# Performance work log

Hardware: AMD Instinct MI355X
Metric: run time of the kernel (lower is better)

## Reference

```python
"""Hybrid parallel-head-group decoder layer (Hymba-style integration).

One trunk layer: pre-RMSNorm -> one combined input projection whose columns are
partitioned among three head groups that read the same normalised input:
  A) MoBA block-sparse causal attention (8 heads x 128, blocks of 256 keys,
     per-query top-3 fully-past blocks chosen by q . mean(k) plus own block),
  B) multi-scale causal pooling mixer (4 channel groups x 128, trailing windows
     2/4/8/16, mean minus token, per-group linear map, per-channel scale),
  C) cross-attention into 256 memory tokens (4 heads x 128).
Each branch is gated by SiLU(gate) of its own width (Mamba-style widening),
outputs are concatenated over head groups and sent through one output
projection, added to the residual stream; final RMSNorm. NoPE throughout.

Inputs:  x (BATCH, SEQ, D_MODEL), mem (BATCH, 256, D_MODEL), per-layer weights.
Output:  (BATCH, SEQ, D_MODEL).
"""
import jax, jax.numpy as jnp
from jax import lax
import numpy as np

D_MODEL = 2048
BATCH = 2
SEQ = 8192
DEPTH = 1

MEM_LEN = 256
HEAD_DIM = 128
D_MIX = D_MODEL
N_MOBA_HEADS = D_MIX // 2 // HEAD_DIM
MOBA_WIDTH = N_MOBA_HEADS * HEAD_DIM
N_MEM_HEADS = 4
MEM_WIDTH = N_MEM_HEADS * HEAD_DIM
POOL_WIDTH = D_MIX - MOBA_WIDTH - MEM_WIDTH
POOL_WINDOWS = (2, 4, 8, 16)
N_POOL_GROUPS = len(POOL_WINDOWS)
POOL_GROUP_DIM = POOL_WIDTH // N_POOL_GROUPS
MOBA_BLOCK = 256
MOBA_TOPK = 3
QUERY_CHUNK = 32
EPS = 1e-6
IN_SIZES = (MOBA_WIDTH, MOBA_WIDTH, MOBA_WIDTH, MOBA_WIDTH,
            POOL_WIDTH, POOL_WIDTH,
            MEM_WIDTH, MEM_WIDTH)
D_IN = sum(IN_SIZES)
IN_OFFSETS = [int(o) for o in np.cumsum(IN_SIZES)[:-1]]


def rmsnorm(x, g):
    xf = x.astype(jnp.float32)
    y = xf * lax.rsqrt(jnp.mean(xf * xf, axis=-1, keepdims=True) + EPS)
    return (y * g.astype(jnp.float32)).astype(x.dtype)


def moba_attention(q, k, v):
    """q, k, v: (B, S, H, Dh) -> (B, S, H, Dh). Causal MoBA with NoPE."""
    B, S, H, Dh = q.shape
    nb = -(-S // MOBA_BLOCK)
    s_pad = nb * MOBA_BLOCK
    pad = ((0, 0), (0, 0), (0, s_pad - S), (0, 0))
    q = jnp.pad(q.transpose(0, 2, 1, 3), pad)
    k = jnp.pad(k.transpose(0, 2, 1, 3), pad)
    v = jnp.pad(v.transpose(0, 2, 1, 3), pad)
    k_blk = k.reshape(B, H, nb, MOBA_BLOCK, Dh)
    v_blk = v.reshape(B, H, nb, MOBA_BLOCK, Dh)
    k_mean = jnp.mean(k_blk.astype(jnp.float32), axis=3)
    n_chunks = s_pad // QUERY_CHUNK
    q_chunks = q.reshape(B, H, n_chunks, QUERY_CHUNK, Dh).transpose(2, 0, 1, 3, 4)
    topk = min(MOBA_TOPK, nb - 1)
    scale = Dh ** -0.5
    b_ix = jnp.arange(B)[:, None, None, None]
    h_ix = jnp.arange(H)[None, :, None, None]
    blk_ids = jnp.arange(nb)

    def chunk(args):
        qc, c = args
        start = c * QUERY_CHUNK
        blk = start // MOBA_BLOCK
        qpos = start + jnp.arange(QUERY_CHUNK)
        kpos = blk * MOBA_BLOCK + jnp.arange(MOBA_BLOCK)
        k_own = lax.dynamic_index_in_dim(k_blk, blk, axis=2, keepdims=False)
        v_own = lax.dynamic_index_in_dim(v_blk, blk, axis=2, keepdims=False)
        s_own = jnp.einsum('bhqd,bhkd->bhqk', qc, k_own).astype(jnp.float32) * scale
        s_own = jnp.where(kpos[None, :] <= qpos[:, None], s_own, -jnp.inf)
        if topk == 0:
            p = jax.nn.softmax(s_own, axis=-1).astype(v.dtype)
            return jnp.einsum('bhqk,bhkd->bhqd', p, v_own)
        gate = jnp.einsum('bhqd,bhnd->bhqn', qc.astype(jnp.float32), k_mean)
        gate = jnp.where(blk_ids < blk, gate, -jnp.inf)
        _, idx = lax.top_k(gate, topk)
        valid = idx < blk
        k_sel = k_blk[b_ix, h_ix, idx]
        v_sel = v_blk[b_ix, h_ix, idx]
        s_sel = jnp.einsum('bhqd,bhqnkd->bhqnk', qc, k_sel).astype(jnp.float32) * scale
        s_sel = jnp.where(valid[..., None], s_sel, -jnp.inf)
        s_sel = s_sel.reshape(B, H, QUERY_CHUNK, topk * MOBA_BLOCK)
        p = jax.nn.softmax(jnp.concatenate([s_sel, s_own], axis=-1), axis=-1).astype(v.dtype)
        p_sel = p[..., :topk * MOBA_BLOCK].reshape(B, H, QUERY_CHUNK, topk, MOBA_BLOCK)
        p_own = p[..., topk * MOBA_BLOCK:]
        return (jnp.einsum('bhqnk,bhqnkd->bhqd', p_sel, v_sel)
                + jnp.einsum('bhqk,bhkd->bhqd', p_own, v_own))

    out = lax.map(chunk, (q_chunks, jnp.arange(n_chunks)))
    out = out.transpose(1, 0, 3, 2, 4).reshape(B, s_pad, H, Dh)
    return out[:, :S]


def multiscale_pool(u, w_pool, pool_scale):
    """u: (B, S, POOL_WIDTH). Causal trailing-window means minus token, per-group linear, per-channel scale."""
    B, S, _ = u.shape
    uf = u.astype(jnp.float32)
    cs = jnp.cumsum(uf, axis=1)
    t = jnp.arange(S)
    outs = []
    for g, w in enumerate(POOL_WINDOWS):
        csg = cs[..., g * POOL_GROUP_DIM:(g + 1) * POOL_GROUP_DIM]
        prev = jnp.pad(csg, ((0, 0), (w, 0), (0, 0)))[:, :S]
        cnt = jnp.minimum(t + 1, w).astype(jnp.float32)[None, :, None]
        outs.append((csg - prev) / cnt)
    pooled = jnp.stack(outs, axis=2) - uf.reshape(B, S, N_POOL_GROUPS, POOL_GROUP_DIM)
    mixed = jnp.einsum('bsgc,gcd->bsgd', pooled.astype(u.dtype), w_pool)
    return mixed.reshape(B, S, POOL_WIDTH) * pool_scale


def memory_attention(q, mem_k, mem_v):
    """q: (B,S,Hm,Dh); mem_k, mem_v: (B,M,Hm,Dh) -> (B,S,Hm,Dh)."""
    s = jnp.einsum('bshd,bmhd->bhsm', q, mem_k).astype(jnp.float32) * (HEAD_DIM ** -0.5)
    p = jax.nn.softmax(s, axis=-1).astype(mem_v.dtype)
    return jnp.einsum('bhsm,bmhd->bshd', p, mem_v)


def hybrid_layer(x, mem, norm_g, mem_norm_g, w_in, w_mem_kv, w_pool, pool_scale, w_out):
    B, S, _ = x.shape
    h = rmsnorm(x, norm_g)
    z = h @ w_in
    q_a, k_a, v_a, g_a, u_p, g_p, q_m, g_m = jnp.split(z, IN_OFFSETS, axis=-1)
    hd = (B, S, N_MOBA_HEADS, HEAD_DIM)
    y_a = moba_attention(q_a.reshape(hd), k_a.reshape(hd), v_a.reshape(hd))
    y_a = y_a.reshape(B, S, MOBA_WIDTH) * jax.nn.silu(g_a)
    y_p = multiscale_pool(u_p, w_pool, pool_scale) * jax.nn.silu(g_p)
    mem_h = rmsnorm(mem, mem_norm_g)
    mk, mv = jnp.split(mem_h @ w_mem_kv, 2, axis=-1)
    M = mem.shape[1]
    y_m = memory_attention(q_m.reshape(B, S, N_MEM_HEADS, HEAD_DIM),
                           mk.reshape(B, M, N_MEM_HEADS, HEAD_DIM),
                           mv.reshape(B, M, N_MEM_HEADS, HEAD_DIM))
    y_m = y_m.reshape(B, S, MEM_WIDTH) * jax.nn.silu(g_m)
    y = jnp.concatenate([y_a, y_p, y_m], axis=-1) @ w_out
    return x + y


def setup_inputs(seed: int = 0) -> dict:
    key = jax.random.key(seed)
    ks = jax.random.split(key, 11)
    f32 = jnp.float32
    x = jax.random.normal(ks[0], (BATCH, SEQ, D_MODEL), f32)
    mem = jax.random.normal(ks[1], (BATCH, MEM_LEN, D_MODEL), f32)
    norm_g = 1.0 + 0.02 * jax.random.normal(ks[2], (DEPTH, D_MODEL), f32)
    mem_norm_g = 1.0 + 0.02 * jax.random.normal(ks[3], (DEPTH, D_MODEL), f32)
    w_in = jax.random.normal(ks[4], (DEPTH, D_MODEL, D_IN), f32) * D_MODEL ** -0.5
    w_mem_kv = jax.random.normal(ks[5], (DEPTH, D_MODEL, 2 * MEM_WIDTH), f32) * D_MODEL ** -0.5
    w_pool = jax.random.normal(ks[6], (DEPTH, N_POOL_GROUPS, POOL_GROUP_DIM, POOL_GROUP_DIM), f32) * POOL_GROUP_DIM ** -0.5
    pool_scale = 1.0 + 0.1 * jax.random.normal(ks[7], (DEPTH, POOL_WIDTH), f32)
    w_out = jax.random.normal(ks[8], (DEPTH, D_MIX, D_MODEL), f32) * D_MIX ** -0.5
    final_norm_g = 1.0 + 0.02 * jax.random.normal(ks[9], (D_MODEL,), f32)
    return {"x": x, "mem": mem, "norm_g": norm_g, "mem_norm_g": mem_norm_g,
            "w_in": w_in, "w_mem_kv": w_mem_kv, "w_pool": w_pool,
            "pool_scale": pool_scale, "w_out": w_out, "final_norm_g": final_norm_g}


def reference(x, mem, norm_g, mem_norm_g, w_in, w_mem_kv, w_pool, pool_scale, w_out, final_norm_g):
    for l in range(DEPTH):
        x = hybrid_layer(x, mem, norm_g[l], mem_norm_g[l], w_in[l], w_mem_kv[l],
                         w_pool[l], pool_scale[l], w_out[l])
    return rmsnorm(x, final_norm_g)
```

## Files before the change

### kernel.hip

```cpp
#include <hip/hip_runtime.h>
#include <hip/hip_cooperative_groups.h>
#include <cstdio>
#include <cstdint>
namespace cg = cooperative_groups;
namespace pg8 {
#define PG8_LAS __attribute__((address_space(3)))
typedef unsigned short bf16_t;
typedef short bf16x8 __attribute__((ext_vector_type(8)));
typedef float f32x4 __attribute__((ext_vector_type(4)));
typedef unsigned u32x4 __attribute__((ext_vector_type(4)));
constexpr int BM = 256, BK = 64, HALF = 128, HTB = HALF * BK * 2  , STAGE_BYTES = 8 * HTB, NXCD = 8, WGM = 8;

__host__ __device__ __forceinline__ int lds_byte(int r, int c) { const int st = (r >> 4) * 2 + (c >> 5), rr = r & 15, cc = c & 31, ob = rr * 64 + cc * 2; return st * 1024 + (ob ^ (((ob >> 9) & 1) << 5)); }
__host__ __device__ __forceinline__ void stage_rc(int b, int& R, int& C) { const int st = b / 1024, sb = b % 1024, swz = sb ^ (((sb >> 9) & 1) << 5); R = (st >> 1) * 16 + swz / 64; C = (st & 1) * 32 + (swz % 64) / 2; }
__host__ __device__ __forceinline__ int perm32(int rho) { const int n = rho >> 4, i = rho & 15; return 8 * (i >> 2) + 4 * n + (i & 3); }

struct Unit { int pm, pn; };
struct Gemm { const bf16_t* A; const bf16_t* Bt; int M, N, K; };

struct StaticOrder {
    int nM, nN, nwg, G, c;
    __host__ __device__ void init(int M, int N, int G_, int c_) { nM = M / BM; nN = N / BM; nwg = nM * nN; G = G_; c = c_; }
    __host__ __device__ bool next(int i, Unit& u) const {
        const long L = (long)i * G + c; if (L >= nwg) return false;
        int wgid = (int)L; { const int q = nwg / NXCD, r = nwg % NXCD, xcd = wgid % NXCD, off = wgid / NXCD; wgid = (xcd < r ? xcd * (q + 1) : r * (q + 1) + (xcd - r) * q) + off; }
        const int nig = WGM * nN, gid = wgid / nig, fm = gid * WGM, gsz = (nM - fm) < WGM ? (nM - fm) : WGM;
        u.pm = fm + ((wgid % nig) % gsz); u.pn = (wgid % nig) / gsz; return true;
    }
    __device__ __forceinline__ void a_ready(const Unit&) const {}
    __device__ __forceinline__ void done(const Unit&) const {}
};

__device__ __forceinline__ unsigned cvt_pk_bf16(float lo, float hi) { unsigned r; asm volatile("v_cvt_pk_bf16_f32 %0, %1, %2" : "=v"(r) : "v"(lo), "v"(hi)); return r; }
typedef float f32x2 __attribute__((ext_vector_type(2)));
__device__ __forceinline__ f32x2 gelu_pk(f32x2 v) {
    const f32x2 av = __builtin_elementwise_abs(v), d = av * 0.2316418882f + 1.0f;
    f32x2 t; t.x = __builtin_amdgcn_rcpf(d.x); t.y = __builtin_amdgcn_rcpf(d.y);
    f32x2 q = t * 0.5307027145f + (-0.7265760135f); q = q * t + 0.7107068705f; q = q * t + (-0.142248368f); q = q * t + 0.127414796f; q = q * t;
    const f32x2 s = (v * v) * (-0.72134752044f);
    f32x2 e; e.x = __builtin_amdgcn_exp2f(s.x); e.y = __builtin_amdgcn_exp2f(s.y);
    const f32x2 m = v * (q * e), r = v - m;
    f32x2 o; o.x = v.x < 0.f ? m.x : r.x; o.y = v.y < 0.f ? m.y : r.y; return o;
}

template <int ACT  > struct EpiBf16 {
    static constexpr bool PERM = true, AFTER_DRAIN = false; static_assert(ACT == 0 || ACT == 1, "EpiBf16: ACT is 0 (none) or 1 (gelu_pk)");
    bf16_t* O; int ldc; const float* bias; int split_cols; size_t split_stride; float scale0;
    __device__ __forceinline__ void operator()(const f32x4 (&acc)[2][2][4][2], const Unit& u, int wr, int wc, int fr, int fq) const {
        const int row0 = u.pm * BM + wr * 64 + fr; int colt = u.pn * BM; bf16_t* base = O;
        float sc = 1.f; if (split_cols) { const int t = colt / split_cols; base += (size_t)t * split_stride; colt -= t * split_cols; if (t == 0) sc = scale0; }
        const int col0 = colt + wc * 32 + 8 * fq, bcol0 = u.pn * BM + wc * 32 + 8 * fq;
        f32x4 bv[2][2];
#pragma unroll
        for (int bj = 0; bj < 2; ++bj)
#pragma unroll
            for (int n = 0; n < 2; ++n) bv[bj][n] = bias ? *(const f32x4*)(bias + bcol0 + bj * HALF + 4 * n) : (f32x4){0.f, 0.f, 0.f, 0.f};
#pragma unroll
        for (int ai = 0; ai < 2; ++ai)
#pragma unroll
            for (int m = 0; m < 4; ++m) { bf16_t* rowp = base + (size_t)(row0 + ai * HALF + m * 16) * ldc + col0;
#pragma unroll
                for (int bj = 0; bj < 2; ++bj) { f32x4 v0 = acc[ai][bj][m][0] + bv[bj][0], v1 = acc[ai][bj][m][1] + bv[bj][1];
                    if (ACT == 1) { f32x2 a = gelu_pk((f32x2){v0[0], v0[1]}), b = gelu_pk((f32x2){v0[2], v0[3]}), c = gelu_pk((f32x2){v1[0], v1[1]}), d = gelu_pk((f32x2){v1[2], v1[3]});
                        v0 = (f32x4){a.x, a.y, b.x, b.y}; v1 = (f32x4){c.x, c.y, d.x, d.y}; }
                    v0 = v0 * sc; v1 = v1 * sc; u32x4 w; w.x = cvt_pk_bf16(v0[0], v0[1]); w.y = cvt_pk_bf16(v0[2], v0[3]); w.z = cvt_pk_bf16(v1[0], v1[1]); w.w = cvt_pk_bf16(v1[2], v1[3]);
                    *(u32x4*)(rowp + bj * HALF) = w; } }
    }
};
template <class Epi, class Sched, bool ALIGN_EPI = false, bool SP2 = false>
__device__ __forceinline__ void gemm_phase(PG8_LAS unsigned char* lds, const Gemm g, const Sched& S, const Epi& E) {
    int tid_ = threadIdx.x; asm volatile("" : "+v"(tid_));
    const int tid = tid_, wid = __builtin_amdgcn_readfirstlane(tid >> 6), lane = tid & 63, wr = wid >> 2, wc = wid & 3, fr = lane & 15, fq = lane >> 4;
    const int K = g.K, nt = K / BK;
    unsigned voffA[2], voffB[2];
#pragma unroll
    for (int i = 0; i < 2; ++i) { int R, C; stage_rc(tid * 16 + i * 8192, R, C); const int Rb = Epi::PERM ? ((R & ~31) + perm32(R & 31)) : R;
        voffA[i] = (unsigned)(R * K + C) * 2u; voffB[i] = (unsigned)(Rb * K + C) * 2u; }
    const size_t kstep = (size_t)(BK * 2);
    const size_t hstep = (size_t)HALF * K * 2;
    const size_t tstep = 2 * hstep;
    const unsigned ldsw = (unsigned)wid * 1024u;
    const int aoff = lds_byte(wr * 64 + fr, fq * 8), boff = lds_byte(wc * 32 + fr, fq * 8);
#define PG8_SA(b, h) (((b) * 2 + (h)) * HTB)
#define PG8_SB(b, h) ((4 + (b) * 2 + (h)) * HTB)
#define PG8_STAGE(bufoff, gbase, voff) do { _Pragma("unroll") for (int _i = 0; _i < 2; ++_i) \
        __builtin_amdgcn_global_load_lds((const unsigned*)((const char*)(gbase) + (voff)[_i]), (PG8_LAS unsigned*)(lds + (bufoff) + ldsw + _i * 8192), 16, 0, 0); } while (0)
#define PG8_LDA(dst, b, h) do { _Pragma("unroll") for (int m = 0; m < 4; ++m) _Pragma("unroll") for (int k = 0; k < 2; ++k) dst[m][k] = *(const PG8_LAS bf16x8*)(lds + PG8_SA(b, h) + aoff + m * 2048 + k * 1024); } while (0)
#define PG8_LDB(dst, b, h) do { _Pragma("unroll") for (int n = 0; n < 2; ++n) _Pragma("unroll") for (int k = 0; k < 2; ++k) dst[n][k] = *(const PG8_LAS bf16x8*)(lds + PG8_SB(b, h) + boff + n * 2048 + k * 1024); } while (0)
#define PG8_MMA(ai, bj, At, Bt) do { __builtin_amdgcn_s_setprio(1); _Pragma("unroll") for (int m = 0; m < 4; ++m) _Pragma("unroll") for (int n = 0; n < 2; ++n) _Pragma("unroll") for (int k = 0; k < 2; ++k) \
        acc[ai][bj][m][n] = __builtin_amdgcn_mfma_f32_16x16x32_bf16(Bt[n][k], At[m][k], acc[ai][bj][m][n], 0, 0, 0); __builtin_amdgcn_s_setprio(0); } while (0)
#define PG8_WAIT_V(n) asm volatile("s_waitcnt vmcnt(" #n ")" ::: "memory")
#define PG8_WAIT_L(n) asm volatile("s_waitcnt lgkmcnt(" #n ")" ::: "memory")
#define PG8_BAR __builtin_amdgcn_s_barrier()
#define PG8_SCHED __builtin_amdgcn_sched_barrier(0)
    Unit cur, nxt; int ui = 0;
    if (!S.next(0, cur)) return;
    f32x4 acc[2][2][4][2];
#pragma unroll
    for (int a = 0; a < 2; ++a)
#pragma unroll
        for (int b = 0; b < 2; ++b)
#pragma unroll
            for (int m = 0; m < 4; ++m)
#pragma unroll
                for (int n = 0; n < 2; ++n) acc[a][b][m][n] = (f32x4){0.f, 0.f, 0.f, 0.f};
    bf16x8 At[4][2], B0[2][2], B1[2][2];
    const char* cA = (const char*)g.A + (size_t)cur.pm * tstep; const char* cB = (const char*)g.Bt + (size_t)cur.pn * tstep;
    S.a_ready(cur);
    if constexpr (SP2) {
        PG8_STAGE(PG8_SB(0, 0), cB, voffB); PG8_STAGE(PG8_SB(0, 1), cB + hstep, voffB); PG8_STAGE(PG8_SA(0, 0), cA, voffA); PG8_STAGE(PG8_SA(0, 1), cA + hstep, voffA);
        if (wr == 1) PG8_BAR;
        PG8_WAIT_V(2); PG8_BAR;
        PG8_STAGE(PG8_SB(1, 0), cB + kstep, voffB); PG8_STAGE(PG8_SA(1, 0), cA + kstep, voffA); PG8_STAGE(PG8_SB(1, 1), cB + hstep + kstep, voffB);
        PG8_WAIT_V(6); PG8_BAR;
    } else {
        PG8_STAGE(PG8_SB(0, 0), cB, voffB); PG8_STAGE(PG8_SA(0, 0), cA, voffA); PG8_STAGE(PG8_SB(0, 1), cB + hstep, voffB); PG8_STAGE(PG8_SA(0, 1), cA + hstep, voffA);
        if (wr == 1) PG8_BAR;
        PG8_WAIT_V(4); PG8_BAR;
        PG8_STAGE(PG8_SB(1, 0), cB + kstep, voffB); PG8_STAGE(PG8_SA(1, 0), cA + kstep, voffA); PG8_STAGE(PG8_SB(1, 1), cB + hstep + kstep, voffB);
        PG8_WAIT_V(6); PG8_BAR;
    }
    for (;;) {
        const bool has_next = S.next(ui + 1, nxt);
        const char* nA = has_next ? (const char*)g.A + (size_t)nxt.pm * tstep : cA; const char* nB = has_next ? (const char*)g.Bt + (size_t)nxt.pn * tstep : cB;
        for (int t = 0; t < nt; t += 2) {
            const bool last = (t == nt - 2);
            const char* a1 = cA + (size_t)(t + 1) * kstep;
            const char* a2 = last ? nA : cA + (size_t)(t + 2) * kstep; const char* b2 = last ? nB : cB + (size_t)(t + 2) * kstep;
            const char* a3 = a2 + kstep; const char* b3 = b2 + kstep;
            if (last && has_next) S.a_ready(nxt);
            if constexpr (SP2) {
            PG8_LDB(B0, 0, 0); PG8_LDB(B1, 0, 1); PG8_SCHED; PG8_LDA(At, 0, 0); PG8_STAGE(PG8_SA(1, 1), a1 + hstep, voffA);
            PG8_WAIT_V(8); PG8_WAIT_L(0); PG8_BAR; PG8_MMA(0, 0, At, B0); PG8_MMA(0, 1, At, B1); PG8_BAR; PG8_SCHED;
            PG8_LDA(At, 0, 1); PG8_STAGE(PG8_SB(0, 0), b2, voffB); PG8_STAGE(PG8_SB(0, 1), b2 + hstep, voffB); PG8_STAGE(PG8_SA(0, 0), a2, voffA);
            PG8_WAIT_V(8); PG8_WAIT_L(0); PG8_BAR; PG8_MMA(1, 0, At, B0); PG8_MMA(1, 1, At, B1); PG8_BAR; PG8_SCHED;
            PG8_LDB(B0, 1, 0); PG8_LDB(B1, 1, 1); PG8_SCHED; PG8_LDA(At, 1, 0); PG8_STAGE(PG8_SA(0, 1), a2 + hstep, voffA);
            PG8_WAIT_V(8); PG8_WAIT_L(0); PG8_BAR; PG8_MMA(0, 0, At, B0); PG8_MMA(0, 1, At, B1); PG8_BAR; PG8_SCHED;
            PG8_LDA(At, 1, 1); PG8_STAGE(PG8_SB(1, 0), b3, voffB); PG8_STAGE(PG8_SB(1, 1), b3 + hstep, voffB); PG8_STAGE(PG8_SA(1, 0), a3, voffA);
            PG8_WAIT_V(8); PG8_WAIT_L(0); PG8_BAR; PG8_MMA(1, 0, At, B0); PG8_MMA(1, 1, At, B1); PG8_BAR; PG8_SCHED;
            } else {
            PG8_LDB(B0, 0, 0); PG8_SCHED; PG8_LDA(At, 0, 0); PG8_STAGE(PG8_SA(1, 1), a1 + hstep, voffA);
            PG8_WAIT_L(8); PG8_BAR; PG8_WAIT_L(0); PG8_MMA(0, 0, At, B0); PG8_BAR; PG8_SCHED;
            PG8_LDB(B1, 0, 1); PG8_STAGE(PG8_SB(0, 0), b2, voffB);
            PG8_BAR; PG8_WAIT_L(0); PG8_MMA(0, 1, At, B1); PG8_BAR;
            PG8_LDA(At, 0, 1); PG8_STAGE(PG8_SA(0, 0), a2, voffA);
            PG8_BAR; PG8_WAIT_L(0); PG8_MMA(1, 0, At, B0); PG8_BAR; PG8_SCHED;
            PG8_STAGE(PG8_SB(0, 1), b2 + hstep, voffB);
            PG8_WAIT_V(6); PG8_BAR; PG8_MMA(1, 1, At, B1); PG8_BAR;
            PG8_LDB(B0, 1, 0); PG8_SCHED; PG8_LDA(At, 1, 0); PG8_STAGE(PG8_SA(0, 1), a2 + hstep, voffA);
            PG8_WAIT_L(8); PG8_BAR; PG8_WAIT_L(0); PG8_MMA(0, 0, At, B0); PG8_BAR; PG8_SCHED;
            PG8_LDB(B1, 1, 1); PG8_STAGE(PG8_SB(1, 0), b3, voffB);
            PG8_BAR; PG8_WAIT_L(0); PG8_MMA(0, 1, At, B1); PG8_BAR;
            PG8_LDA(At, 1, 1); PG8_STAGE(PG8_SA(1, 0), a3, voffA);
            PG8_BAR; PG8_WAIT_L(0); PG8_MMA(1, 0, At, B0); PG8_BAR; PG8_SCHED;
            PG8_STAGE(PG8_SB(1, 1), b3 + hstep, voffB);
            PG8_WAIT_V(6); PG8_BAR; PG8_MMA(1, 1, At, B1); PG8_BAR;
            }
        }
        if constexpr (ALIGN_EPI) { if (wr == 0) PG8_BAR; }
        if constexpr (!Epi::AFTER_DRAIN) { E(acc, cur, wr, wc, fr, fq); S.done(cur); }
        if (!has_next) break;
#pragma unroll
        for (int a = 0; a < 2; ++a)
#pragma unroll
            for (int b = 0; b < 2; ++b)
#pragma unroll
                for (int m = 0; m < 4; ++m)
#pragma unroll
                    for (int n = 0; n < 2; ++n) acc[a][b][m][n] = (f32x4){0.f, 0.f, 0.f, 0.f};
        cur = nxt; cA = nA; cB = nB; ++ui;
        if constexpr (ALIGN_EPI) { if (wr == 1) PG8_BAR; }
    }
    PG8_WAIT_V(0);
    if constexpr (!ALIGN_EPI) { if (wr == 0) PG8_BAR; }
    PG8_BAR;
    if constexpr (Epi::AFTER_DRAIN) { E.fused(acc, cur, wr, wc, fr, fq, lds, wid, lane); S.done(cur); }
#undef PG8_SA
#undef PG8_SB
#undef PG8_STAGE
#undef PG8_LDA
#undef PG8_LDB
#undef PG8_MMA
#undef PG8_WAIT_V
#undef PG8_WAIT_L
#undef PG8_BAR
#undef PG8_SCHED
}
}
constexpr int BATCH = 2, SEQ = 8192, DM = 2048, NTOK = BATCH * SEQ, DIN = 6144, MEML = 256;
constexpr int NH = 8, HD = 128, NHM = 4, NBLK = 32, BLK = 256;
constexpr int ZQ = 0, ZK = 1024, ZV = 2048, ZGA = 3072, ZU = 4096, ZGP = 4608, ZQM = 5120, ZGM = 5632;
constexpr float EPS = 1e-6f;
constexpr float SM_C = 0.08838834764831845f * 1.4426950408889634f;

constexpr size_t MiB = 1u << 20;
constexpr size_t WS_CNT = 0; constexpr size_t WS_BAR = 524288, BAR_BYTES = 16384;
constexpr int MISC_OFF = 147456 - 64;
constexpr size_t WS_KMH = 1 * MiB, WS_KML = WS_KMH + 131072, WS_WPT = WS_KML + 131072;
constexpr size_t WS_MK = 2 * MiB;
constexpr size_t WS_MVT = 3 * MiB;
constexpr size_t WS_MEMH = 4 * MiB;
constexpr size_t WS_WMEMT = 6 * MiB;
constexpr size_t WS_WOUTT = 10 * MiB;
constexpr size_t WS_WINT = 18 * MiB;
constexpr size_t WS_LIST = 42 * MiB;
constexpr size_t WS_ML = 58 * MiB;
constexpr size_t WS_H = 64 * MiB;
constexpr size_t WS_Y = WS_H;
constexpr size_t WS_Z = 128 * MiB;
constexpr size_t WS_VT = 320 * MiB;
constexpr size_t WS_OP = 352 * MiB;
constexpr size_t WS_END = 480 * MiB;

constexpr int LDS_BYTES = 147456;
constexpr int KL_OFF = 0, KL_STRIDE = 272, VL_OFF = 256 * KL_STRIDE, VL_STRIDE = 528, PRE_OFF = VL_OFF + 128 * VL_STRIDE;
static_assert(PRE_OFF + 532 * 4 <= 147456 - 64, "lds map");

#define LAS __attribute__((address_space(3)))
typedef unsigned short bf16;
typedef short bf16x8 __attribute__((ext_vector_type(8)));
typedef float f32x4 __attribute__((ext_vector_type(4)));
typedef float f32x16 __attribute__((ext_vector_type(16)));
typedef unsigned u32x4 __attribute__((ext_vector_type(4)));
typedef unsigned u32x2 __attribute__((ext_vector_type(2)));
typedef float f32x2_t __attribute__((ext_vector_type(2)));
typedef __bf16 bf16x2_t __attribute__((ext_vector_type(2)));
#define DI __device__ __forceinline__
DI unsigned cvtpk(float lo, float hi) { f32x2_t v = {lo, hi}; bf16x2_t b = __builtin_convertvector(v, bf16x2_t); return __builtin_bit_cast(unsigned, b); }
DI float bflo(unsigned u) { return __uint_as_float(u << 16); }
DI float bfhi(unsigned u) { return __uint_as_float(u & 0xffff0000u); }
DI float wave_sum(float v) {
#pragma unroll
    for (int o = 1; o < 64; o <<= 1) v += __shfl_xor(v, o);
    return v;
}
DI int crow(int i, int h) { return (i & 3) + 8 * (i >> 2) + 4 * h; }
DI int pi32(int r) { return (r & ~12) | ((r & 4) << 1) | ((r & 8) >> 1); }
DI float silu(float g) { return g / (1.0f + __expf(-g)); }
#define MFMA32(a, b, c) __builtin_amdgcn_mfma_f32_32x32x16_bf16((a), (b), (c), 0, 0, 0)

struct Params {
    const float *x, *mem, *norm_g, *mem_norm_g, *w_in, *w_mem_kv, *w_pool, *pool_scale, *w_out, *final_g;
    float* out; unsigned char* ws;
};

struct EpiResF32 {
    static constexpr bool PERM = false, AFTER_DRAIN = false;
    const float* base; float* out; int ldc;
    __device__ __forceinline__ void operator()(const pg8::f32x4 (&acc)[2][2][4][2], const pg8::Unit& u, int wr, int wc, int fr, int fq) const {
        const int col0 = u.pn * pg8::BM + wc * 32 + 4 * fq;
#pragma unroll
        for (int ai = 0; ai < 2; ++ai)
#pragma unroll
            for (int m = 0; m < 4; ++m) {
                const size_t off = (size_t)(u.pm * pg8::BM + ai * pg8::HALF + wr * 64 + m * 16 + fr) * ldc + col0;
#pragma unroll
                for (int bj = 0; bj < 2; ++bj)
#pragma unroll
                    for (int n = 0; n < 2; ++n) {
                        const pg8::f32x4 b = *(const pg8::f32x4*)(base + off + bj * pg8::HALF + n * 16);
                        *(pg8::f32x4*)(out + off + bj * pg8::HALF + n * 16) = acc[ai][bj][m][n] + b;
                    }
            }
    }
};
struct EpiZ {
    static constexpr bool PERM = true, AFTER_DRAIN = false;
    bf16* O; int ldc;
    __device__ __forceinline__ void operator()(const pg8::f32x4 (&acc)[2][2][4][2], const pg8::Unit& u, int wr, int wc, int fr, int fq) const {
        const int row0 = u.pm * pg8::BM + wr * 64 + fr; const int col0 = u.pn * pg8::BM + wc * 32 + 8 * fq;
#pragma unroll
        for (int ai = 0; ai < 2; ++ai)
#pragma unroll
            for (int m = 0; m < 4; ++m) { bf16* rowp = O + (size_t)(row0 + ai * pg8::HALF + m * 16) * ldc + col0;
#pragma unroll
                for (int bj = 0; bj < 2; ++bj) { const pg8::f32x4 v0 = acc[ai][bj][m][0], v1 = acc[ai][bj][m][1];
                    u32x4 w; w.x = cvtpk(v0[0], v0[1]); w.y = cvtpk(v0[2], v0[3]); w.z = cvtpk(v1[0], v1[1]); w.w = cvtpk(v1[2], v1[3]);
                    *(u32x4*)(rowp + bj * pg8::HALF) = w; } }
    }
};

DI void transpose_item(const float* W, int K, int N, bf16* WT, LAS float* scr, int item, int lane) {
    const int nblk = N / 32, kb = item / nblk, nb = item % nblk, k0 = 64 * kb, n0 = 32 * nb;
#pragma unroll 8
    for (int i = 0; i < 32; ++i) { const int kk = 2 * i + (lane >> 5); scr[kk * 33 + (lane & 31)] = W[(size_t)(k0 + kk) * N + n0 + (lane & 31)]; }
    __builtin_amdgcn_fence(__ATOMIC_RELEASE, "wavefront"); asm volatile("s_waitcnt lgkmcnt(0)" ::: "memory");
    const int c = lane & 7;
#pragma unroll
    for (int j = 0; j < 4; ++j) { const int n = (lane >> 3) + 8 * j; const LAS float* s = scr + (8 * c) * 33 + n;
        u32x4 o; o.x = cvtpk(s[0 * 33], s[1 * 33]); o.y = cvtpk(s[2 * 33], s[3 * 33]); o.z = cvtpk(s[4 * 33], s[5 * 33]); o.w = cvtpk(s[6 * 33], s[7 * 33]);
        *(u32x4*)(WT + (size_t)(n0 + n) * K + k0 + 8 * c) = o; }
    asm volatile("s_waitcnt lgkmcnt(0)" ::: "memory");
}
DI void rms_row_bf16(const float* xrow, const float* g, bf16* orow, int lane) {
    const f32x4* xr = (const f32x4*)xrow + lane; const f32x4* gr = (const f32x4*)g + lane;
    f32x4 v[8]; float s = 0.f;
#pragma unroll
    for (int j = 0; j < 8; ++j) { v[j] = xr[64 * j]; s += (v[j].x * v[j].x + v[j].y * v[j].y) + (v[j].z * v[j].z + v[j].w * v[j].w); }
    const float rstd = 1.0f / sqrtf(wave_sum(s) * (1.f / DM) + EPS);
    u32x2* o8 = (u32x2*)orow + lane;
#pragma unroll
    for (int j = 0; j < 8; ++j) { const f32x4 gg = gr[64 * j]; u32x2 w; w.x = cvtpk(v[j].x * rstd * gg.x, v[j].y * rstd * gg.y); w.y = cvtpk(v[j].z * rstd * gg.z, v[j].w * rstd * gg.w); o8[64 * j] = w; }
}
DI void rms_row_f32(float* row, const float* g, int lane) {
    f32x4* xr = (f32x4*)row + lane; const f32x4* gr = (const f32x4*)g + lane;
    f32x4 v[8]; float s = 0.f;
#pragma unroll
    for (int j = 0; j < 8; ++j) { v[j] = xr[64 * j]; s += (v[j].x * v[j].x + v[j].y * v[j].y) + (v[j].z * v[j].z + v[j].w * v[j].w); }
    const float rstd = 1.0f / sqrtf(wave_sum(s) * (1.f / DM) + EPS);
#pragma unroll
    for (int j = 0; j < 8; ++j) { const f32x4 gg = gr[64 * j]; xr[64 * j] = v[j] * rstd * gg; }
}

DI void attn_core(const LAS unsigned char* lds, const bf16x8 (&qf)[8], int ntiles, bool causal, int qlocal, int r, int hh, f32x16 (&o)[4], float& m, float& l) {
    m = -1e30f; l = 0.f;
#pragma unroll
    for (int dt = 0; dt < 4; ++dt)
#pragma unroll
        for (int i = 0; i < 16; ++i) o[dt][i] = 0.f;
    const LAS unsigned char* kbase = lds + KL_OFF + pi32(r) * KL_STRIDE + 16 * hh;
    const LAS unsigned char* vbase = lds + VL_OFF + r * VL_STRIDE + 16 * hh;
    for (int kt = 0; kt < ntiles; ++kt) {
        f32x16 s;
#pragma unroll
        for (int i = 0; i < 16; ++i) s[i] = 0.f;
        const LAS unsigned char* kp = kbase + kt * 32 * KL_STRIDE;
#pragma unroll
        for (int d0 = 0; d0 < 8; ++d0) { const bf16x8 kf = *(const LAS bf16x8*)(kp + 32 * d0); s = MFMA32(kf, qf[d0], s); }
        if (causal) {
#pragma unroll
            for (int i = 0; i < 16; ++i) { const int kl = 32 * kt + 16 * (i >> 3) + 8 * hh + (i & 7); if (kl > qlocal) s[i] = -INFINITY; }
        }
        float mx = s[0];
#pragma unroll
        for (int i = 1; i < 16; ++i) mx = fmaxf(mx, s[i]);
        mx = fmaxf(mx, __shfl_xor(mx, 32));
        const float mn = fmaxf(m, mx);
        const float alpha = __builtin_amdgcn_exp2f((m - mn) * SM_C);
        const float mnc = mn * SM_C;
        float ps = 0.f;
#pragma unroll
        for (int i = 0; i < 16; ++i) { s[i] = __builtin_amdgcn_exp2f(s[i] * SM_C - mnc); ps += s[i]; }
        l = l * alpha + ps; m = mn;
#pragma unroll
        for (int dt = 0; dt < 4; ++dt)
#pragma unroll
            for (int i = 0; i < 16; ++i) o[dt][i] *= alpha;
        u32x4 p0, p1;
        p0.x = cvtpk(s[0], s[1]); p0.y = cvtpk(s[2], s[3]); p0.z = cvtpk(s[4], s[5]); p0.w = cvtpk(s[6], s[7]);
        p1.x = cvtpk(s[8], s[9]); p1.y = cvtpk(s[10], s[11]); p1.z = cvtpk(s[12], s[13]); p1.w = cvtpk(s[14], s[15]);
        const bf16x8 pb0 = __builtin_bit_cast(bf16x8, p0), pb1 = __builtin_bit_cast(bf16x8, p1);
        const LAS unsigned char* vp = vbase + kt * 64;
#pragma unroll
        for (int dt = 0; dt < 4; ++dt) {
            const bf16x8 v0 = *(const LAS bf16x8*)(vp + dt * 32 * VL_STRIDE);
            const bf16x8 v1 = *(const LAS bf16x8*)(vp + dt * 32 * VL_STRIDE + 32);
            o[dt] = MFMA32(v0, pb0, o[dt]);
            o[dt] = MFMA32(v1, pb1, o[dt]);
        }
    }
}
DI void attn_core2(const LAS unsigned char* lds, const bf16x8 (&qf)[8], bool causal, int qlocal, int r, int hh, f32x16 (&o)[4], float& m2, float& l) {
    const LAS unsigned char* kbase = lds + KL_OFF + pi32(r) * KL_STRIDE + 16 * hh;
    const LAS unsigned char* vbase = lds + VL_OFF + r * VL_STRIDE + 16 * hh;
    f32x16 s[8];
#pragma unroll
    for (int kt = 0; kt < 8; ++kt) {
        f32x16 a;
#pragma unroll
        for (int i = 0; i < 16; ++i) a[i] = 0.f;
        const LAS unsigned char* kp = kbase + kt * 32 * KL_STRIDE;
#pragma unroll
        for (int d0 = 0; d0 < 8; ++d0) { const bf16x8 kf = *(const LAS bf16x8*)(kp + 32 * d0); a = MFMA32(kf, qf[d0], a); }
        s[kt] = a;
    }
    if (causal) {
        const int qh = qlocal - 8 * hh;
#pragma unroll
        for (int kt = 0; kt < 8; ++kt)
#pragma unroll
            for (int i = 0; i < 16; ++i) { if (32 * kt + 16 * (i >> 3) + (i & 7) > qh) s[kt][i] = -INFINITY; }
    }
    float mx = s[0][0];
#pragma unroll
    for (int kt = 0; kt < 8; ++kt)
#pragma unroll
        for (int i = 0; i < 16; ++i) mx = fmaxf(mx, s[kt][i]);
    mx = fmaxf(mx, __shfl_xor(mx, 32));
    const float mc = mx * SM_C;
    float ls = 0.f;
    u32x4 pb[8][2];
#pragma unroll
    for (int kt = 0; kt < 8; ++kt) {
        float e[16];
#pragma unroll
        for (int i = 0; i < 16; ++i) { e[i] = __builtin_amdgcn_exp2f(s[kt][i] * SM_C - mc); ls += e[i]; }
        pb[kt][0].x = cvtpk(e[0], e[1]); pb[kt][0].y = cvtpk(e[2], e[3]); pb[kt][0].z = cvtpk(e[4], e[5]); pb[kt][0].w = cvtpk(e[6], e[7]);
        pb[kt][1].x = cvtpk(e[8], e[9]); pb[kt][1].y = cvtpk(e[10], e[11]); pb[kt][1].z = cvtpk(e[12], e[13]); pb[kt][1].w = cvtpk(e[14], e[15]);
    }
#pragma unroll
    for (int dt = 0; dt < 4; ++dt)
#pragma unroll
        for (int i = 0; i < 16; ++i) o[dt][i] = 0.f;
#pragma unroll
    for (int kt = 0; kt < 8; ++kt) {
        const LAS unsigned char* vp = vbase + kt * 64;
#pragma unroll
        for (int dt = 0; dt < 4; ++dt) {
            const bf16x8 v0 = *(const LAS bf16x8*)(vp + dt * 32 * VL_STRIDE);
            const bf16x8 v1 = *(const LAS bf16x8*)(vp + dt * 32 * VL_STRIDE + 32);
            o[dt] = MFMA32(v0, __builtin_bit_cast(bf16x8, pb[kt][0]), o[dt]);
            o[dt] = MFMA32(v1, __builtin_bit_cast(bf16x8, pb[kt][1]), o[dt]);
        }
    }
    l = ls + __shfl_xor(ls, 32);
    m2 = mc;
}
DI void store_row_bf16(bf16* rowp, const f32x16 (&o)[4], float sc, int hh, bool pred) {
#pragma unroll
    for (int dt = 0; dt < 4; ++dt)
#pragma unroll
        for (int a = 0; a < 2; ++a) {
            const unsigned xa = cvtpk(o[dt][8 * a] * sc, o[dt][8 * a + 1] * sc), xb = cvtpk(o[dt][8 * a + 2] * sc, o[dt][8 * a + 3] * sc);
            const unsigned ya = cvtpk(o[dt][8 * a + 4] * sc, o[dt][8 * a + 5] * sc), yb = cvtpk(o[dt][8 * a + 6] * sc, o[dt][8 * a + 7] * sc);
            const auto r1 = __builtin_amdgcn_permlane32_swap(xa, ya, false, false);
            const auto r2 = __builtin_amdgcn_permlane32_swap(xb, yb, false, false);
            u32x4 w; w.x = r1[0]; w.y = r2[0]; w.z = r1[1]; w.w = r2[1];
            if (pred) *(u32x4*)(rowp + 32 * dt + 16 * a + 8 * hh) = w;
        }
}
DI void load_kv(LAS unsigned char* lds, const bf16* Kg, size_t kstride, const bf16* Vg, size_t vstride, int tid_in) {
    int tid = tid_in; asm volatile("" : "+v"(tid));
#pragma unroll
    for (int it = 0; it < 8; ++it) { const int id = tid + 512 * it, row = id >> 4, ch = id & 15;
        const u32x4 v = *(const u32x4*)(Kg + (size_t)row * kstride + ch * 8); *(LAS u32x4*)(lds + KL_OFF + row * KL_STRIDE + ch * 16) = v; }
#pragma unroll
    for (int it = 0; it < 8; ++it) { const int id = tid + 512 * it, d = id >> 5, ch = id & 31;
        const u32x4 v = *(const u32x4*)(Vg + (size_t)d * vstride + ch * 8); *(LAS u32x4*)(lds + VL_OFF + d * VL_STRIDE + ch * 16) = v; }
}
DI void load_q(bf16x8 (&qf)[8], const bf16* qrow, int hh) {
#pragma unroll
    for (int d0 = 0; d0 < 8; ++d0) qf[d0] = *(const bf16x8*)(qrow + 16 * d0 + 8 * hh);
}

typedef __attribute__((address_space(1))) unsigned gu32;
#define XB_TMO      128
#define XB_XCNT(j)  (256  + 64 * (j))
#define XB_XSUB(j)  (1280 + 64 * (j))
#define XB_XGEN(j)  (2304 + 64 * (j))
#define XB_TOP      3328
#define XB_TOPGEN   3392
#define XCD_BAR_WORDS 3456
#define XB_SPIN_CAP (1u << 18)

__device__ __forceinline__ unsigned xb_ld(unsigned* p)              { return __hip_atomic_load(p, __ATOMIC_RELAXED, __HIP_MEMORY_SCOPE_AGENT); }
__device__ __forceinline__ unsigned xb_add(unsigned* p, unsigned v) { return __hip_atomic_fetch_add(p, v, __ATOMIC_RELAXED, __HIP_MEMORY_SCOPE_AGENT); }
__device__ __forceinline__ unsigned xb_xcc_id() { return (unsigned)__builtin_amdgcn_s_getreg((3 << 11) | 20) & 0xFu; }
#define XB_SPIN(cond, bar) do { unsigned _sp = 0; while (cond) { __builtin_amdgcn_s_sleep(1); \
    if ((++_sp & 255u) == 0u) { if (xb_ld(&(bar)[XB_TMO])) break; if (_sp > XB_SPIN_CAP) { atomicAdd(&(bar)[XB_TMO], 1u); break; } } } } while (0)

struct XcdBarrier {
    unsigned* bar; unsigned x;
    volatile LAS unsigned* st;
};

__device__ __forceinline__ XcdBarrier xcd_barrier_post(unsigned* bar, volatile LAS unsigned* st) {
    XcdBarrier b; b.bar = bar; b.x = xb_xcc_id(); b.st = st;
    if (threadIdx.x == 0) (void)xb_add(&bar[XB_XCNT(b.x)], 1u);
    return b;
}
__device__ __forceinline__ void xcd_barrier_complete(unsigned* bar, unsigned x, unsigned& nloc, unsigned& nx) {
    const unsigned G = gridDim.x * gridDim.y * gridDim.z;
    unsigned sum, cnt, mine, sp = 0u;
    for (;;) {
        sum = 0u; cnt = 0u; mine = 0u;
#pragma unroll
        for (unsigned j = 0; j < 16; ++j) { const unsigned c = xb_ld(&bar[XB_XCNT(j)]); sum += c; cnt += (c > 0u) ? 1u : 0u; mine = (j == x) ? c : mine; }
        if (sum == G) break;
        __builtin_amdgcn_s_sleep(1);
        if ((++sp & 255u) == 0u) { if (xb_ld(&bar[XB_TMO])) break; if (sp > XB_SPIN_CAP) { atomicAdd(&bar[XB_TMO], 1u); break; } }
    }
    nloc = mine > 0u ? mine : 1u; nx = cnt > 0u ? cnt : 1u;
}

__device__ __forceinline__ void xcd_barrier(const XcdBarrier& b) {
    asm volatile("s_waitcnt vmcnt(0)" ::: "memory");
    __syncthreads();
    if (threadIdx.x == 0) {
        unsigned* bar = b.bar;
        __builtin_amdgcn_s_waitcnt(0);
        unsigned nloc = b.st[0], nx = b.st[1];
        if (nloc == 0u) { xcd_barrier_complete(bar, b.x, nloc, nx); b.st[0] = nloc; b.st[1] = nx; }
        const unsigned old = xb_add(&bar[XB_XSUB(b.x)], 1u);
        const unsigned gen = old / nloc;
        if (old + 1u == (gen + 1u) * nloc) {
            __builtin_amdgcn_fence(__ATOMIC_RELEASE, "agent");
            asm volatile("s_waitcnt vmcnt(0)" ::: "memory");
            const unsigned og = xb_add(&bar[XB_TOP], 1u);
            const unsigned tg = og / nx;
            if (og + 1u == (tg + 1u) * nx) xb_add(&bar[XB_TOPGEN], 1u);
            else XB_SPIN(xb_ld(&bar[XB_TOPGEN]) == tg, bar);
            __builtin_amdgcn_fence(__ATOMIC_ACQUIRE, "agent");
            xb_add(&bar[XB_XGEN(b.x)], 1u);
            asm volatile("s_waitcnt vmcnt(0)" ::: "memory");
        } else {
            XB_SPIN(xb_ld(&bar[XB_XGEN(b.x)]) == gen, bar);
            __builtin_amdgcn_fence(__ATOMIC_ACQUIRE, "agent");
            asm volatile("s_waitcnt vmcnt(0)" ::: "memory");
        }
    }
    __syncthreads();
}

__global__ void __launch_bounds__(512, 2) hybrid_fwd(Params p) {
    extern __shared__ __attribute__((aligned(16))) unsigned char lds_raw[];
    LAS unsigned char* lds = (LAS unsigned char*)lds_raw;
    cg::grid_group grid = cg::this_grid();
    const int tid = threadIdx.x, lane = tid & 63, wave = __builtin_amdgcn_readfirstlane(tid >> 6);
    const int G = gridDim.x, bx = blockIdx.x;
    const int gw = bx * 8 + wave, NGW = G * 8;
    const int r = lane & 31, hh = lane >> 5;
    unsigned char* ws = p.ws;
    if (tid < 16) ((LAS unsigned*)(lds + MISC_OFF))[tid] = 0u;
    __syncthreads();
    XcdBarrier bar = xcd_barrier_post((unsigned*)(ws + WS_BAR), (volatile LAS unsigned*)(lds + MISC_OFF));
    unsigned* gcount = (unsigned*)(ws + WS_CNT);
    bf16* KMH = (bf16*)(ws + WS_KMH); bf16* KML = (bf16*)(ws + WS_KML); bf16* WPT = (bf16*)(ws + WS_WPT);
    bf16* MK = (bf16*)(ws + WS_MK); bf16* MVT = (bf16*)(ws + WS_MVT); bf16* MEMH = (bf16*)(ws + WS_MEMH);
    bf16* WMEMT = (bf16*)(ws + WS_WMEMT); bf16* WOUTT = (bf16*)(ws + WS_WOUTT); bf16* WINT = (bf16*)(ws + WS_WINT);
    unsigned* LIST = (unsigned*)(ws + WS_LIST); f32x2_t* MLB = (f32x2_t*)(ws + WS_ML);
    bf16* H = (bf16*)(ws + WS_H); bf16* Y = (bf16*)(ws + WS_Y); bf16* Z = (bf16*)(ws + WS_Z); bf16* VT = (bf16*)(ws + WS_VT); bf16* OP = (bf16*)(ws + WS_OP);

    {
        LAS float* scr = (LAS float*)(lds + wave * 16384);
        constexpr int I_IN = (DM / 64) * (DIN / 32), I_OUT = (DM / 64) * (DM / 32), I_MEM = (DM / 64) * (1024 / 32), I_POOL = 4 * 2 * 4;
        constexpr int NIT = I_IN + I_OUT + I_MEM + I_POOL;
        for (int it = gw; it < NIT; it += NGW) {
            int q = it;
            if (q < I_IN) { transpose_item(p.w_in, DM, DIN, WINT, scr, q, lane); continue; } q -= I_IN;
            if (q < I_OUT) { transpose_item(p.w_out, DM, DM, WOUTT, scr, q, lane); continue; } q -= I_OUT;
            if (q < I_MEM) { transpose_item(p.w_mem_kv, DM, 1024, WMEMT, scr, q, lane); continue; } q -= I_MEM;
            { const int g = q >> 3; transpose_item(p.w_pool + g * 16384, 128, 128, WPT + g * 16384, scr, q & 7, lane); }
        }
        for (int m = gw; m < NTOK + BATCH * MEML; m += NGW) {
            if (m < NTOK) rms_row_bf16(p.x + (size_t)m * DM, p.norm_g, H + (size_t)m * DM, lane);
            else { const int mm = m - NTOK; rms_row_bf16(p.mem + (size_t)mm * DM, p.mem_norm_g, MEMH + (size_t)mm * DM, lane); }
        }
        if (bx == 0) gcount[tid] = 0u;
    }
    grid.sync();

    {
        pg8::Gemm g{H, WINT, NTOK, DIN, DM}; pg8::StaticOrder S; S.init(NTOK, DIN, G, bx);
        EpiZ E{Z, DIN};
        pg8::gemm_phase<EpiZ, pg8::StaticOrder, true, true>(lds, g, S, E);
    }
    xcd_barrier(bar);

    {
        for (int tt = gw; tt < 32 * 64; tt += NGW) {
            const int tr = tt >> 6, tc = tt & 63, row = lane & 15, quad = lane >> 4;
            const bf16* ap = MEMH + (size_t)(16 * tr + row) * DM + quad * 8;
            const bf16* bp = WMEMT + (size_t)(16 * tc + row) * DM + quad * 8;
            f32x4 acc = {0.f, 0.f, 0.f, 0.f};
#pragma unroll 8
            for (int k0 = 0; k0 < DM; k0 += 32) {
                const bf16x8 a = *(const bf16x8*)(ap + k0), b = *(const bf16x8*)(bp + k0);
                acc = __builtin_amdgcn_mfma_f32_16x16x32_bf16(a, b, acc, 0, 0, 0);
            }
            const int gc = 16 * tc + row, gr0 = 16 * tr + quad * 4;
            if (gc < 512) {
#pragma unroll
                for (int j = 0; j < 4; ++j) MK[(size_t)(gr0 + j) * 512 + gc] = (bf16)(cvtpk(acc[j], 0.f) & 0xffffu);
            } else {
                const int dc = gc - 512, hm = dc >> 7, d = dc & 127, b = gr0 >> 8, m0 = gr0 & 255;
                u32x2 w; w.x = cvtpk(acc[0], acc[1]); w.y = cvtpk(acc[2], acc[3]);
                *(u32x2*)(MVT + ((size_t)((b * NHM + hm) * 128 + d)) * 256 + m0) = w;
            }
        }
        LAS unsigned* vt32 = (LAS unsigned*)lds;
        LAS bf16* vt16 = (LAS bf16*)lds;
        LAS float* ksum = (LAS float*)(lds + 256 * 65 * 4);
        for (int item = bx; item < BATCH * NH * NBLK; item += G) {
            const int j = item & 31, h = (item >> 5) & 7, b = item >> 8;
            const size_t tok0 = (size_t)b * SEQ + (size_t)j * BLK;
            {
                const int c2 = tid & 63, w = tid >> 6;
                float a0 = 0.f, a1 = 0.f;
                const bf16* kp = Z + (tok0 + 32 * w) * DIN + ZK + h * HD + 2 * c2;
#pragma unroll 8
                for (int rr = 0; rr < 32; ++rr) { const unsigned u = *(const unsigned*)(kp + (size_t)rr * DIN); a0 += bflo(u); a1 += bfhi(u); }
                ksum[w * 128 + 2 * c2] = a0; ksum[w * 128 + 2 * c2 + 1] = a1;
            }
#pragma unroll
            for (int it = 0; it < 8; ++it) { const int id = tid + 512 * it, row = id >> 4, ch = id & 15;
                const u32x4 v = *(const u32x4*)(Z + (tok0 + row) * DIN + ZV + h * HD + ch * 8);
                LAS unsigned* d = vt32 + row * 65 + ch * 4; d[0] = v.x; d[1] = v.y; d[2] = v.z; d[3] = v.w; }
            __syncthreads();
            if (tid < 128) {
                float s = 0.f;
#pragma unroll
                for (int w = 0; w < 8; ++w) s += ksum[w * 128 + tid];
                s *= (1.0f / 256.0f);
                const unsigned hi = cvtpk(s, 0.f) & 0xffffu; const float lo = s - __uint_as_float(hi << 16);
                KMH[(size_t)item * 128 + tid] = (bf16)hi; KML[(size_t)item * 128 + tid] = (bf16)(cvtpk(lo, 0.f) & 0xffffu);
            }
#pragma unroll
            for (int it = 0; it < 8; ++it) { const int d = (tid >> 5) + 16 * it, kc = tid & 31;
                unsigned e[8];
#pragma unroll
                for (int jj = 0; jj < 8; ++jj) e[jj] = vt16[(8 * kc + jj) * 130 + d];
                u32x4 o; o.x = e[0] | (e[1] << 16); o.y = e[2] | (e[3] << 16); o.z = e[4] | (e[5] << 16); o.w = e[6] | (e[7] << 16);
                *(u32x4*)(VT + ((size_t)((b * NH + h) * 128 + d)) * SEQ + j * BLK + 8 * kc) = o; }
            __syncthreads();
        }
    }
    xcd_barrier(bar);

    {
        LAS float* gl = (LAS float*)lds;
        LAS unsigned* lcnt = (LAS unsigned*)(lds + 8 * 32 * 33 * 4);
        LAS unsigned* lbase = lcnt + 32;
        for (int item = bx; item < BATCH * NH * NBLK; item += G) {
            const int i = item & 31, h = (item >> 5) & 7, b = item >> 8, bh = item >> 5;
            if (i == 0) continue;
            const int s_q = i * BLK + wave * 32 + r;
            bf16x8 qf[8]; load_q(qf, Z + ((size_t)b * SEQ + s_q) * DIN + ZQ + h * HD, hh);
            f32x16 acc;
#pragma unroll
            for (int ii = 0; ii < 16; ++ii) acc[ii] = 0.f;
            const bf16* kmh = KMH + ((size_t)(bh * 32 + r)) * 128 + 8 * hh; const bf16* kml = KML + ((size_t)(bh * 32 + r)) * 128 + 8 * hh;
#pragma unroll
            for (int d0 = 0; d0 < 8; ++d0) { const bf16x8 a = *(const bf16x8*)(kmh + 16 * d0); acc = MFMA32(a, qf[d0], acc); }
#pragma unroll
            for (int d0 = 0; d0 < 8; ++d0) { const bf16x8 a = *(const bf16x8*)(kml + 16 * d0); acc = MFMA32(a, qf[d0], acc); }
#pragma unroll
            for (int ii = 0; ii < 16; ++ii) gl[(wave * 32 + r) * 33 + crow(ii, hh)] = acc[ii];
            if (tid < 32) lcnt[tid] = 0u;
            __syncthreads();
            int i0 = -1, i1 = -1, i2 = -1; unsigned r0 = 0, r1 = 0, r2 = 0;
            if (hh == 0) {
                float v0 = -INFINITY, v1 = -INFINITY, v2 = -INFINITY;
                const LAS float* gp = gl + (wave * 32 + r) * 33;
                for (int n = 0; n < i; ++n) {
                    const float v = gp[n];
                    if (v > v0) { v2 = v1; i2 = i1; v1 = v0; i1 = i0; v0 = v; i0 = n; }
                    else if (v > v1) { v2 = v1; i2 = i1; v1 = v; i1 = n; }
                    else if (v > v2) { v2 = v; i2 = n; }
                }
                if (i0 >= 0) r0 = atomicAdd((unsigned*)(lcnt + i0), 1u);
                if (i1 >= 0) r1 = atomicAdd((unsigned*)(lcnt + i1), 1u);
                if (i2 >= 0) r2 = atomicAdd((unsigned*)(lcnt + i2), 1u);
            }
            __syncthreads();
            if (tid < i) lbase[tid] = atomicAdd(gcount + bh * 32 + tid, lcnt[tid]);
            __syncthreads();
            if (hh == 0) {
                if (i0 >= 0) LIST[(size_t)(bh * 32 + i0) * 8192 + lbase[i0] + r0] = (unsigned)s_q;
                if (i1 >= 0) LIST[(size_t)(bh * 32 + i1) * 8192 + lbase[i1] + r1] = (unsigned)s_q | (1u << 16);
                if (i2 >= 0) LIST[(size_t)(bh * 32 + i2) * 8192 + lbase[i2] + r2] = (unsigned)s_q | (2u << 16);
            }
            __syncthreads();
        }
        for (int it = gw; it < (NTOK / 32) * 4; it += NGW) {
            const int g = it & 3, tt = it >> 2, T0 = tt * 32, win = 2 << g;
            const int tok = T0 + r, tpos = tok & (SEQ - 1);
            const int cnt = (tpos + 1 < win) ? tpos + 1 : win;
            const float fc = (float)cnt;
            f32x16 acc[4];
#pragma unroll
            for (int dt = 0; dt < 4; ++dt)
#pragma unroll
                for (int ii = 0; ii < 16; ++ii) acc[dt][ii] = 0.f;
            const bf16* up = Z + (size_t)tok * DIN + ZU + g * 128 + 8 * hh;
            const bf16* wp = WPT + (size_t)g * 16384 + (size_t)r * 128 + 8 * hh;
            for (int kk = 0; kk < 8; ++kk) {
                float sm[8];
                const u32x4 u0 = *(const u32x4*)(up + 16 * kk);
                sm[0] = bflo(u0.x); sm[1] = bfhi(u0.x); sm[2] = bflo(u0.y); sm[3] = bfhi(u0.y); sm[4] = bflo(u0.z); sm[5] = bfhi(u0.z); sm[6] = bflo(u0.w); sm[7] = bfhi(u0.w);
                float own[8];
#pragma unroll
                for (int e = 0; e < 8; ++e) own[e] = sm[e];
                for (int w = 1; w < win; ++w) {
                    if (w < cnt) {
                        const u32x4 u = *(const u32x4*)(up + 16 * kk - (size_t)w * DIN);
                        sm[0] += bflo(u.x); sm[1] += bfhi(u.x); sm[2] += bflo(u.y); sm[3] += bfhi(u.y); sm[4] += bflo(u.z); sm[5] += bfhi(u.z); sm[6] += bflo(u.w); sm[7] += bfhi(u.w);
                    }
                }
                u32x4 pa;
                pa.x = cvtpk(sm[0] / fc - own[0], sm[1] / fc - own[1]); pa.y = cvtpk(sm[2] / fc - own[2], sm[3] / fc - own[3]);
                pa.z = cvtpk(sm[4] / fc - own[4], sm[5] / fc - own[5]); pa.w = cvtpk(sm[6] / fc - own[6], sm[7] / fc - own[7]);
                const bf16x8 a = __builtin_bit_cast(bf16x8, pa);
#pragma unroll
                for (int dt = 0; dt < 4; ++dt) { const bf16x8 bb = *(const bf16x8*)(wp + (size_t)dt * 32 * 128 + 16 * kk); acc[dt] = MFMA32(a, bb, acc[dt]); }
            }
#pragma unroll
            for (int dt = 0; dt < 4; ++dt) {
                const int col = g * 128 + 32 * dt + r; const float ps = p.pool_scale[col];
                bf16 gpv[16];
#pragma unroll
                for (int ii = 0; ii < 16; ++ii) gpv[ii] = Z[(size_t)(T0 + crow(ii, hh)) * DIN + ZGP + col];
#pragma unroll
                for (int ii = 0; ii < 16; ++ii) {
                    const size_t t2 = (size_t)(T0 + crow(ii, hh));
                    Y[t2 * DM + 1024 + col] = (bf16)(cvtpk(acc[dt][ii] * ps * silu(bflo((unsigned)gpv[ii])), 0.f) & 0xffffu);
                }
            }
        }
    }
    xcd_barrier(bar);

    {
        LAS unsigned* pre = (LAS unsigned*)(lds + PRE_OFF);
        LAS unsigned* ctr = pre + 528;
        {
            const unsigned nun = ((gcount[tid] + 31u) >> 5) + 8u;
            unsigned v = nun;
#pragma unroll
            for (int off = 1; off < 64; off <<= 1) { const unsigned n = __shfl_up(v, off); if (lane >= off) v += n; }
            if (lane == 63) pre[516 + wave] = v;
            __syncthreads();
            unsigned wb = 0;
            for (int w = 0; w < wave; ++w) wb += pre[516 + w];
            pre[tid + 1] = wb + v; if (tid == 0) pre[0] = 0u;
            __syncthreads();
        }
        const unsigned TL = (unsigned)__builtin_amdgcn_readfirstlane((int)pre[512]), T = TL + 8u * 256u;
        unsigned u = (unsigned)__builtin_amdgcn_readfirstlane((int)(((unsigned long long)T * (unsigned)bx) / (unsigned)G));
        const unsigned u1 = (unsigned)__builtin_amdgcn_readfirstlane((int)(((unsigned long long)T * (unsigned)(bx + 1)) / (unsigned)G));
        while (u < u1) {
            int lid; unsigned lstart, lendf;
            if (u >= TL) { const unsigned k = (u - TL) >> 8; lid = 512 + (int)k; lstart = TL + 256u * k; lendf = lstart + 256u; }
            else { int lo = 0, hi2 = 512; while (hi2 - lo > 1) { const int mid = (lo + hi2) >> 1; if ((unsigned)__builtin_amdgcn_readfirstlane((int)pre[mid]) <= u) lo = mid; else hi2 = mid; } lid = lo;
                   lstart = (unsigned)__builtin_amdgcn_readfirstlane((int)pre[lid]); lendf = (unsigned)__builtin_amdgcn_readfirstlane((int)pre[lid + 1]); }
            const unsigned lend = lendf < u1 ? lendf : u1;
            const bool ismem = lid >= 512;
            const int b = ismem ? ((lid - 512) >> 2) : (lid >> 8), h = ismem ? ((lid - 512) & 3) : ((lid >> 5) & 7), jblk = lid & 31;
            __syncthreads();
            if (ismem) load_kv(lds, MK + (size_t)(b * MEML) * 512 + h * HD, 512, MVT + (size_t)((b * NHM + h) * 128) * 256, 256, tid);
            else load_kv(lds, Z + ((size_t)b * SEQ + (size_t)jblk * BLK) * DIN + ZK + h * HD, DIN, VT + (size_t)((b * NH + h) * 128) * SEQ + jblk * BLK, SEQ, tid);
            if (tid == 0) *ctr = u;
            __syncthreads();
            const unsigned cnt = ismem ? 0u : (unsigned)__builtin_amdgcn_readfirstlane((int)gcount[lid]);
            const unsigned ng = (cnt + 31u) >> 5;
            for (;;) {
                unsigned my = 0;
                if (lane == 0) my = atomicAdd((unsigned*)ctr, 1u);
                my = (unsigned)__builtin_amdgcn_readfirstlane((int)my);
                if (my >= lend) break;
                const unsigned ui = my - lstart;
                int s_q, slot = 3, qloc = 0; bool valid = true, causal = false;
                if (ismem) s_q = (int)ui * 32 + r;
                else if (ui < ng) {
                    unsigned e_i = ui * 32u + (unsigned)r; valid = e_i < cnt; if (!valid) e_i = cnt - 1u;
                    const unsigned e = LIST[(size_t)lid * 8192 + e_i];
                    s_q = (int)(e & 0xffffu); slot = (int)(e >> 16);
                } else { const int qt = 7 - (int)(ui - ng); s_q = jblk * BLK + qt * 32 + r; qloc = qt * 32 + r; causal = true; }
                const size_t tok = (size_t)b * SEQ + s_q;
                bf16x8 qf[8]; load_q(qf, Z + tok * DIN + (ismem ? ZQM : ZQ) + h * HD, hh);
                f32x16 o[4]; float m2, l;
                attn_core2(lds, qf, causal, qloc, r, hh, o, m2, l);
                const float inv = 1.0f / l;
                if (ismem) {
                    const bf16* gp = Z + tok * DIN + ZGM + h * HD + 4 * hh;
#pragma unroll
                    for (int dt = 0; dt < 4; ++dt) {
                        u32x2 gv[4];
#pragma unroll
                        for (int g4 = 0; g4 < 4; ++g4) gv[g4] = *(const u32x2*)(gp + 32 * dt + 8 * g4);
#pragma unroll
                        for (int g4 = 0; g4 < 4; ++g4) {
                            o[dt][4 * g4] *= silu(bflo(gv[g4].x)); o[dt][4 * g4 + 1] *= silu(bfhi(gv[g4].x)); o[dt][4 * g4 + 2] *= silu(bflo(gv[g4].y)); o[dt][4 * g4 + 3] *= silu(bfhi(gv[g4].y)); }
                    }
                }
                bf16* rowp = ismem ? (Y + tok * DM + 1536 + h * HD) : (OP + (((size_t)slot * NTOK + tok) * NH + h) * HD);
                store_row_bf16(rowp, o, inv, hh, valid);
                if (!ismem && valid && hh == 0) { f32x2_t ml = {m2, l}; MLB[((size_t)slot * NTOK + tok) * NH + h] = ml; }
            }
            u = lend;
        }
        __syncthreads();
    }
    xcd_barrier(bar);

    for (int it = bx; it < NTOK / 4; it += G) {
        int tid5 = threadIdx.x; asm volatile("" : "+v"(tid5));
        const size_t tok = (size_t)4 * it + (tid5 >> 7); const int c = tid5 & 127, h = c >> 4;
        const int blk = (int)(tok & (SEQ - 1)) >> 8, nv = blk < 3 ? blk : 3;
        f32x2_t ml[4]; u32x4 pv[4];
#pragma unroll
        for (int k = 0; k < 4; ++k) { ml[k] = MLB[((size_t)k * NTOK + tok) * NH + h]; pv[k] = *(const u32x4*)(OP + ((size_t)k * NTOK + tok) * (NH * HD) + c * 8); }
        const u32x4 gv = *(const u32x4*)(Z + tok * DIN + ZGA + c * 8);
        float M = ml[3].x;
#pragma unroll
        for (int k = 0; k < 3; ++k) if (k < nv) M = fmaxf(M, ml[k].x);
        float wk[4], L = 0.f;
#pragma unroll
        for (int k = 0; k < 4; ++k) { wk[k] = (k == 3 || k < nv) ? ml[k].y * __builtin_amdgcn_exp2f(ml[k].x - M) : 0.f; L += wk[k]; }
        const float inv = 1.0f / L;
        float acc[8];
#pragma unroll
        for (int e = 0; e < 8; ++e) acc[e] = 0.f;
#pragma unroll
        for (int k = 0; k < 4; ++k) if (k == 3 || k < nv) {
            acc[0] += wk[k] * bflo(pv[k].x); acc[1] += wk[k] * bfhi(pv[k].x); acc[2] += wk[k] * bflo(pv[k].y); acc[3] += wk[k] * bfhi(pv[k].y);
            acc[4] += wk[k] * bflo(pv[k].z); acc[5] += wk[k] * bfhi(pv[k].z); acc[6] += wk[k] * bflo(pv[k].w); acc[7] += wk[k] * bfhi(pv[k].w);
        }
        u32x4 w;
        w.x = cvtpk(acc[0] * inv * silu(bflo(gv.x)), acc[1] * inv * silu(bfhi(gv.x))); w.y = cvtpk(acc[2] * inv * silu(bflo(gv.y)), acc[3] * inv * silu(bfhi(gv.y)));
        w.z = cvtpk(acc[4] * inv * silu(bflo(gv.z)), acc[5] * inv * silu(bfhi(gv.z))); w.w = cvtpk(acc[6] * inv * silu(bflo(gv.w)), acc[7] * inv * silu(bfhi(gv.w)));
        *(u32x4*)(Y + tok * DM + c * 8) = w;
    }
    xcd_barrier(bar);

    {
        pg8::Gemm g{Y, WOUTT, NTOK, DM, DM}; pg8::StaticOrder S; S.init(NTOK, DM, G, bx);
        EpiResF32 E{p.x, p.out, DM};
        pg8::gemm_phase<EpiResF32, pg8::StaticOrder, true, true>(lds, g, S, E);
    }
    xcd_barrier(bar);

    { int lane7 = threadIdx.x & 63; asm volatile("" : "+v"(lane7));
      for (int m = gw; m < NTOK; m += NGW) rms_row_f32(p.out + (size_t)m * DM, p.final_g, lane7); }
}

extern "C" void kernel_launch(void* const* d_in, const int* in_sizes, int n_in, void* d_out, int out_size, void* d_ws, size_t ws_size, hipStream_t stream) {
    static int grid = 0;
    if (grid == 0) {
        if (n_in != 10 || in_sizes[0] != NTOK * DM || out_size != NTOK * DM || ws_size < WS_END) {
            fprintf(stderr, "kernel_launch: unexpected shapes (n_in %d, in0 %d, out %d, ws %zu)\n", n_in, n_in > 0 ? in_sizes[0] : -1, out_size, ws_size); grid = -1; return; }
        int dev = 0, cus = 0, per_cu = 0;
        hipGetDevice(&dev); hipDeviceGetAttribute(&cus, hipDeviceAttributeMultiprocessorCount, dev);
        if (hipFuncSetAttribute((const void*)hybrid_fwd, hipFuncAttributeMaxDynamicSharedMemorySize, LDS_BYTES) != hipSuccess) { fprintf(stderr, "kernel_launch: hipFuncSetAttribute failed\n"); grid = -1; return; }
        if (hipOccupancyMaxActiveBlocksPerMultiprocessor(&per_cu, (const void*)hybrid_fwd, 512, LDS_BYTES) != hipSuccess || per_cu < 1) { fprintf(stderr, "kernel_launch: occupancy query says %d\n", per_cu); per_cu = 1; }
        (void)hipGetLastError();
        grid = cus;
    }
    if (grid < 0) return;
    Params p{};
    p.x = (const float*)d_in[0]; p.mem = (const float*)d_in[1]; p.norm_g = (const float*)d_in[2]; p.mem_norm_g = (const float*)d_in[3];
    p.w_in = (const float*)d_in[4]; p.w_mem_kv = (const float*)d_in[5]; p.w_pool = (const float*)d_in[6]; p.pool_scale = (const float*)d_in[7];
    p.w_out = (const float*)d_in[8]; p.final_g = (const float*)d_in[9]; p.out = (float*)d_out; p.ws = (unsigned char*)d_ws;
    if (hipMemsetAsync((char*)d_ws + WS_BAR, 0, BAR_BYTES, stream) != hipSuccess) { fprintf(stderr, "memset failed\n"); return; }
    void* args[] = {&p};
    hipError_t e = hipLaunchCooperativeKernel((const void*)hybrid_fwd, dim3(grid), dim3(512), args, LDS_BYTES, stream);
    if (e != hipSuccess) fprintf(stderr, "cooperative launch failed: %s (grid %d)\n", hipGetErrorString(e), grid);
}
```

Before: 1.006 ms.

## Split MoBA attention core into halves with causal skip and Q prefetch pipelining

Restructures the block attention core into two 128-key halves with an online-softmax merge. Diagonal query tiles in the first half of the block now skip the second half entirely. The work loop grabs and decodes the next work item and prefetches its Q fragments while the current one computes, and the K/V fragment loads are software-pipelined around the MFMAs with scheduling barriers. It also recomputes lane ids from mbcnt instead of keeping threadIdx live to reduce register pressure, makes grid.sync optional behind an xcd barrier, and adds REP debug repetition macros, at the cost of more code complexity and register use for the double-buffered state.

```diff
diff --git a/kernel.hip b/kernel.hip
--- a/kernel.hip
+++ b/kernel.hip
@@ -68,8 +68,8 @@
     }
 };
 template <class Epi, class Sched, bool ALIGN_EPI = false, bool SP2 = false>
-__device__ __forceinline__ void gemm_phase(PG8_LAS unsigned char* lds, const Gemm g, const Sched& S, const Epi& E) {
-    int tid_ = threadIdx.x; asm volatile("" : "+v"(tid_));
+__device__ __forceinline__ void gemm_phase(PG8_LAS unsigned char* lds, const Gemm g, const Sched& S, const Epi& E, const int wave_in) {
+    int tid_ = wave_in * 64 + (int)__builtin_amdgcn_mbcnt_hi(~0u, __builtin_amdgcn_mbcnt_lo(~0u, 0u)); asm volatile("" : "+v"(tid_));
     const int tid = tid_, wid = __builtin_amdgcn_readfirstlane(tid >> 6), lane = tid & 63, wr = wid >> 2, wc = wid & 3, fr = lane & 15, fq = lane >> 4;
     const int K = g.K, nt = K / BK;
     unsigned voffA[2], voffB[2];
@@ -187,6 +187,9 @@
 #undef PG8_SCHED
 }
 }
+#ifndef REP
+#define REP -1
+#endif
 constexpr int BATCH = 2, SEQ = 8192, DM = 2048, NTOK = BATCH * SEQ, DIN = 6144, MEML = 256;
 constexpr int NH = 8, HD = 128, NHM = 4, NBLK = 32, BLK = 256;
 constexpr int ZQ = 0, ZK = 1024, ZV = 2048, ZGA = 3072, ZU = 4096, ZGP = 4608, ZQM = 5120, ZGM = 5632;
@@ -226,6 +229,7 @@
 typedef float f32x2_t __attribute__((ext_vector_type(2)));
 typedef __bf16 bf16x2_t __attribute__((ext_vector_type(2)));
 #define DI __device__ __forceinline__
+#define LANEID() ((int)__builtin_amdgcn_mbcnt_hi(~0u, __builtin_amdgcn_mbcnt_lo(~0u, 0u)))
 DI unsigned cvtpk(float lo, float hi) { f32x2_t v = {lo, hi}; bf16x2_t b = __builtin_convertvector(v, bf16x2_t); return __builtin_bit_cast(unsigned, b); }
 DI float bflo(unsigned u) { return __uint_as_float(u << 16); }
 DI float bfhi(unsigned u) { return __uint_as_float(u & 0xffff0000u); }
@@ -241,7 +245,7 @@
 
 struct Params {
     const float *x, *mem, *norm_g, *mem_norm_g, *w_in, *w_mem_kv, *w_pool, *pool_scale, *w_out, *final_g;
-    float* out; unsigned char* ws;
+    float* out; unsigned char* ws; long long coop_sync;
 };
 
 struct EpiResF32 {
@@ -360,61 +364,115 @@
         }
     }
 }
-DI void attn_core2(const LAS unsigned char* lds, const bf16x8 (&qf)[8], bool causal, int qlocal, int r, int hh, f32x16 (&o)[4], float& m2, float& l) {
+#define SB() __builtin_amdgcn_sched_barrier(0)
+DI void ldk8(bf16x8 (&kf)[8], const LAS unsigned char* kp) {
+#pragma unroll
+    for (int d0 = 0; d0 < 8; ++d0) kf[d0] = *(const LAS bf16x8*)(kp + 32 * d0);
+}
+DI void ldv8(bf16x8 (&vf)[8], const LAS unsigned char* vp) {
+#pragma unroll
+    for (int dt = 0; dt < 4; ++dt) { vf[2 * dt] = *(const LAS bf16x8*)(vp + dt * 32 * VL_STRIDE); vf[2 * dt + 1] = *(const LAS bf16x8*)(vp + dt * 32 * VL_STRIDE + 32); }
+}
+DI void qk_half(f32x16 (&s)[4], const LAS unsigned char* kp, const bf16x8 (&qf)[8]) {
+    bf16x8 kf[8];
+    ldk8(kf, kp); SB();
+#pragma unroll
+    for (int t = 0; t < 4; ++t) {
+        f32x16 a;
+#pragma unroll
+        for (int i = 0; i < 16; ++i) a[i] = 0.f;
+#pragma unroll
+        for (int d0 = 0; d0 < 8; ++d0) {
+            a = MFMA32(kf[d0], qf[d0], a);
+            if (t < 3) kf[d0] = *(const LAS bf16x8*)(kp + (t + 1) * 32 * KL_STRIDE + 32 * d0);
+            SB();
+        }
+        s[t] = a;
+    }
+}
+DI void pv_half(f32x16 (&o)[4], const LAS unsigned char* vp, const u32x4 (&p)[4][2]) {
+    bf16x8 vf[8];
+    ldv8(vf, vp); SB();
+#pragma unroll
+    for (int t = 0; t < 4; ++t) {
+#pragma unroll
+        for (int j = 0; j < 8; ++j) {
+            o[j >> 1] = MFMA32(vf[j], __builtin_bit_cast(bf16x8, p[t][j & 1]), o[j >> 1]);
+            if (t < 3) vf[j] = *(const LAS bf16x8*)(vp + (t + 1) * 64 + (j >> 1) * 32 * VL_STRIDE + (j & 1) * 32);
+            SB();
+        }
+    }
+}
+DI float half_max(f32x16 (&s)[4], bool causal, int qt, float limf, int tbase) {
+    if (causal) {
+#pragma unroll
+        for (int t = 0; t < 4; ++t) {
+            if (tbase + t > qt) {
+#pragma unroll
+                for (int i = 0; i < 16; ++i) s[t][i] = -1e30f;
+            } else if (tbase + t == qt) {
+#pragma unroll
+                for (int i = 0; i < 16; ++i) { const float c = (float)(16 * (i >> 3) + (i & 7)); s[t][i] = __builtin_fmaf(fminf(limf - c, 0.f), 1e30f, s[t][i]); }
+            }
+        }
+    }
+    float mx = s[0][0];
+#pragma unroll
+    for (int t = 0; t < 4; ++t)
+#pragma unroll
+        for (int i = 0; i < 16; ++i) mx = fmaxf(mx, s[t][i]);
+    return fmaxf(mx, __shfl_xor(mx, 32));
+}
+DI float half_exp(const f32x16 (&s)[4], float mc, u32x4 (&p)[4][2]) {
+    float ls = 0.f;
+#pragma unroll
+    for (int t = 0; t < 4; ++t) {
+        float e[16];
+#pragma unroll
+        for (int i = 0; i < 16; ++i) { e[i] = __builtin_amdgcn_exp2f(s[t][i] * SM_C - mc); ls += e[i]; }
+        p[t][0].x = cvtpk(e[0], e[1]); p[t][0].y = cvtpk(e[2], e[3]); p[t][0].z = cvtpk(e[4], e[5]); p[t][0].w = cvtpk(e[6], e[7]);
+        p[t][1].x = cvtpk(e[8], e[9]); p[t][1].y = cvtpk(e[10], e[11]); p[t][1].z = cvtpk(e[12], e[13]); p[t][1].w = cvtpk(e[14], e[15]);
+    }
+    return ls;
+}
+DI void core_qk(const LAS unsigned char* lds, const bf16x8 (&qf)[8], bool causal, int qt, int nhalf, int r, int hh, u32x4 (&pA)[4][2], u32x4 (&pB)[4][2], float& fA, float& lsum, float& m2) {
     const LAS unsigned char* kbase = lds + KL_OFF + pi32(r) * KL_STRIDE + 16 * hh;
+    const float limf = (float)(r - 8 * hh);
+    float mA, lA, lB = 0.f, M;
+    fA = 1.f;
+    {
+        f32x16 s[4];
+        qk_half(s, kbase, qf);
+        mA = half_max(s, causal, qt, limf, 0);
+        lA = half_exp(s, mA * SM_C, pA);
+    }
+    M = mA;
+    if (nhalf > 1) {
+        f32x16 s[4];
+        qk_half(s, kbase + 128 * KL_STRIDE, qf);
+        const float mB = half_max(s, causal, qt, limf, 4);
+        M = fmaxf(mA, mB);
+        fA = __builtin_amdgcn_exp2f((mA - M) * SM_C);
+        lB = half_exp(s, M * SM_C, pB);
+    }
+    const float ls = lA * fA + lB;
+    lsum = ls + __shfl_xor(ls, 32);
+    m2 = M * SM_C;
+}
+DI void core_pv(const LAS unsigned char* lds, const u32x4 (&pA)[4][2], const u32x4 (&pB)[4][2], float fA, int nhalf, int r, int hh, f32x16 (&o)[4]) {
     const LAS unsigned char* vbase = lds + VL_OFF + r * VL_STRIDE + 16 * hh;
-    f32x16 s[8];
-#pragma unroll
-    for (int kt = 0; kt < 8; ++kt) {
-        f32x16 a;
-#pragma unroll
-        for (int i = 0; i < 16; ++i) a[i] = 0.f;
-        const LAS unsigned char* kp = kbase + kt * 32 * KL_STRIDE;
-#pragma unroll
-        for (int d0 = 0; d0 < 8; ++d0) { const bf16x8 kf = *(const LAS bf16x8*)(kp + 32 * d0); a = MFMA32(kf, qf[d0], a); }
-        s[kt] = a;
-    }
-    if (causal) {
-        const int qh = qlocal - 8 * hh;
-#pragma unroll
-        for (int kt = 0; kt < 8; ++kt)
-#pragma unroll
-            for (int i = 0; i < 16; ++i) { if (32 * kt + 16 * (i >> 3) + (i & 7) > qh) s[kt][i] = -INFINITY; }
-    }
-    float mx = s[0][0];
-#pragma unroll
-    for (int kt = 0; kt < 8; ++kt)
-#pragma unroll
-        for (int i = 0; i < 16; ++i) mx = fmaxf(mx, s[kt][i]);
-    mx = fmaxf(mx, __shfl_xor(mx, 32));
-    const float mc = mx * SM_C;
-    float ls = 0.f;
-    u32x4 pb[8][2];
-#pragma unroll
-    for (int kt = 0; kt < 8; ++kt) {
-        float e[16];
-#pragma unroll
-        for (int i = 0; i < 16; ++i) { e[i] = __builtin_amdgcn_exp2f(s[kt][i] * SM_C - mc); ls += e[i]; }
-        pb[kt][0].x = cvtpk(e[0], e[1]); pb[kt][0].y = cvtpk(e[2], e[3]); pb[kt][0].z = cvtpk(e[4], e[5]); pb[kt][0].w = cvtpk(e[6], e[7]);
-        pb[kt][1].x = cvtpk(e[8], e[9]); pb[kt][1].y = cvtpk(e[10], e[11]); pb[kt][1].z = cvtpk(e[12], e[13]); pb[kt][1].w = cvtpk(e[14], e[15]);
-    }
 #pragma unroll
     for (int dt = 0; dt < 4; ++dt)
 #pragma unroll
         for (int i = 0; i < 16; ++i) o[dt][i] = 0.f;
-#pragma unroll
-    for (int kt = 0; kt < 8; ++kt) {
-        const LAS unsigned char* vp = vbase + kt * 64;
-#pragma unroll
-        for (int dt = 0; dt < 4; ++dt) {
-            const bf16x8 v0 = *(const LAS bf16x8*)(vp + dt * 32 * VL_STRIDE);
-            const bf16x8 v1 = *(const LAS bf16x8*)(vp + dt * 32 * VL_STRIDE + 32);
-            o[dt] = MFMA32(v0, __builtin_bit_cast(bf16x8, pb[kt][0]), o[dt]);
-            o[dt] = MFMA32(v1, __builtin_bit_cast(bf16x8, pb[kt][1]), o[dt]);
-        }
-    }
-    l = ls + __shfl_xor(ls, 32);
-    m2 = mc;
+    pv_half(o, vbase, pA);
+    if (nhalf > 1) {
+#pragma unroll
+        for (int dt = 0; dt < 4; ++dt)
+#pragma unroll
+            for (int i = 0; i < 16; ++i) o[dt][i] *= fA;
+        pv_half(o, vbase + 256, pB);
+    }
 }
 DI void store_row_bf16(bf16* rowp, const f32x16 (&o)[4], float sc, int hh, bool pred) {
 #pragma unroll
@@ -460,12 +518,12 @@
     if ((++_sp & 255u) == 0u) { if (xb_ld(&(bar)[XB_TMO])) break; if (_sp > XB_SPIN_CAP) { atomicAdd(&(bar)[XB_TMO], 1u); break; } } } } while (0)
 
 struct XcdBarrier {
-    unsigned* bar; unsigned x;
+    unsigned* bar; unsigned x; unsigned w;
     volatile LAS unsigned* st;
 };
 
 __device__ __forceinline__ XcdBarrier xcd_barrier_post(unsigned* bar, volatile LAS unsigned* st) {
-    XcdBarrier b; b.bar = bar; b.x = xb_xcc_id(); b.st = st;
+    XcdBarrier b; b.bar = bar; b.x = xb_xcc_id(); b.st = st; b.w = (unsigned)__builtin_amdgcn_readfirstlane((int)(threadIdx.x >> 6));
     if (threadIdx.x == 0) (void)xb_add(&bar[XB_XCNT(b.x)], 1u);
     return b;
 }
@@ -486,7 +544,7 @@
 __device__ __forceinline__ void xcd_barrier(const XcdBarrier& b) {
     asm volatile("s_waitcnt vmcnt(0)" ::: "memory");
     __syncthreads();
-    if (threadIdx.x == 0) {
+    if (b.w == 0u && LANEID() == 0) {
         unsigned* bar = b.bar;
         __builtin_amdgcn_s_waitcnt(0);
         unsigned nloc = b.st[0], nx = b.st[1];
@@ -516,12 +574,13 @@
     extern __shared__ __attribute__((aligned(16))) unsigned char lds_raw[];
     LAS unsigned char* lds = (LAS unsigned char*)lds_raw;
     cg::grid_group grid = cg::this_grid();
-    const int tid = threadIdx.x, lane = tid & 63, wave = __builtin_amdgcn_readfirstlane(tid >> 6);
+    const int wave = __builtin_amdgcn_readfirstlane((int)(threadIdx.x >> 6));
+#define IDS() int lane = LANEID(); asm volatile("" : "+v"(lane)); const int tid = wave * 64 + lane, r = lane & 31, hh = lane >> 5; (void)tid; (void)r; (void)hh
+    const int tid0 = threadIdx.x;
     const int G = gridDim.x, bx = blockIdx.x;
     const int gw = bx * 8 + wave, NGW = G * 8;
-    const int r = lane & 31, hh = lane >> 5;
     unsigned char* ws = p.ws;
-    if (tid < 16) ((LAS unsigned*)(lds + MISC_OFF))[tid] = 0u;
+    if (tid0 < 16) ((LAS unsigned*)(lds + MISC_OFF))[tid0] = 0u;
     __syncthreads();
     XcdBarrier bar = xcd_barrier_post((unsigned*)(ws + WS_BAR), (volatile LAS unsigned*)(lds + MISC_OFF));
     unsigned* gcount = (unsigned*)(ws + WS_CNT);
@@ -532,6 +591,7 @@
     bf16* H = (bf16*)(ws + WS_H); bf16* Y = (bf16*)(ws + WS_Y); bf16* Z = (bf16*)(ws + WS_Z); bf16* VT = (bf16*)(ws + WS_VT); bf16* OP = (bf16*)(ws + WS_OP);
 
     {
+        IDS();
         LAS float* scr = (LAS float*)(lds + wave * 16384);
         constexpr int I_IN = (DM / 64) * (DIN / 32), I_OUT = (DM / 64) * (DM / 32), I_MEM = (DM / 64) * (1024 / 32), I_POOL = 4 * 2 * 4;
         constexpr int NIT = I_IN + I_OUT + I_MEM + I_POOL;
@@ -548,16 +608,18 @@
         }
         if (bx == 0) gcount[tid] = 0u;
     }
-    grid.sync();
+    if (p.coop_sync != 0) grid.sync();
+    xcd_barrier(bar);
 
     {
         pg8::Gemm g{H, WINT, NTOK, DIN, DM}; pg8::StaticOrder S; S.init(NTOK, DIN, G, bx);
         EpiZ E{Z, DIN};
-        pg8::gemm_phase<EpiZ, pg8::StaticOrder, true, true>(lds, g, S, E);
+        pg8::gemm_phase<EpiZ, pg8::StaticOrder, true, true>(lds, g, S, E, wave);
     }
     xcd_barrier(bar);
 
     {
+        IDS();
         for (int tt = gw; tt < 32 * 64; tt += NGW) {
             const int tr = tt >> 6, tc = tt & 63, row = lane & 15, quad = lane >> 4;
             const bf16* ap = MEMH + (size_t)(16 * tr + row) * DM + quad * 8;
@@ -618,6 +680,7 @@
     xcd_barrier(bar);
 
     {
+        IDS();
         LAS float* gl = (LAS float*)lds;
         LAS unsigned* lcnt = (LAS unsigned*)(lds + 8 * 32 * 33 * 4);
         LAS unsigned* lbase = lcnt + 32;
@@ -662,6 +725,7 @@
             }
             __syncthreads();
         }
+        for (int rep = 0; rep < (REP == 3 ? 2 : 1); ++rep)
         for (int it = gw; it < (NTOK / 32) * 4; it += NGW) {
             const int g = it & 3, tt = it >> 2, T0 = tt * 32, win = 2 << g;
             const int tok = T0 + r, tpos = tok & (SEQ - 1);
@@ -710,7 +774,8 @@
     }
     xcd_barrier(bar);
 
-    {
+    for (int rep = 0; rep < (REP == 4 ? 2 : 1); ++rep) {
+        IDS();
         LAS unsigned* pre = (LAS unsigned*)(lds + PRE_OFF);
         LAS unsigned* ctr = pre + 528;
         {
@@ -743,48 +808,63 @@
             __syncthreads();
             const unsigned cnt = ismem ? 0u : (unsigned)__builtin_amdgcn_readfirstlane((int)gcount[lid]);
             const unsigned ng = (cnt + 31u) >> 5;
-            for (;;) {
-                unsigned my = 0;
-                if (lane == 0) my = atomicAdd((unsigned*)ctr, 1u);
-                my = (unsigned)__builtin_amdgcn_readfirstlane((int)my);
-                if (my >= lend) break;
-                const unsigned ui = my - lstart;
-                int s_q, slot = 3, qloc = 0; bool valid = true, causal = false;
-                if (ismem) s_q = (int)ui * 32 + r;
-                else if (ui < ng) {
-                    unsigned e_i = ui * 32u + (unsigned)r; valid = e_i < cnt; if (!valid) e_i = cnt - 1u;
-                    const unsigned e = LIST[(size_t)lid * 8192 + e_i];
-                    s_q = (int)(e & 0xffffu); slot = (int)(e >> 16);
-                } else { const int qt = 7 - (int)(ui - ng); s_q = jblk * BLK + qt * 32 + r; qloc = qt * 32 + r; causal = true; }
-                const size_t tok = (size_t)b * SEQ + s_q;
-                bf16x8 qf[8]; load_q(qf, Z + tok * DIN + (ismem ? ZQM : ZQ) + h * HD, hh);
-                f32x16 o[4]; float m2, l;
-                attn_core2(lds, qf, causal, qloc, r, hh, o, m2, l);
-                const float inv = 1.0f / l;
-                if (ismem) {
-                    const bf16* gp = Z + tok * DIN + ZGM + h * HD + 4 * hh;
-#pragma unroll
-                    for (int dt = 0; dt < 4; ++dt) {
-                        u32x2 gv[4];
-#pragma unroll
-                        for (int g4 = 0; g4 < 4; ++g4) gv[g4] = *(const u32x2*)(gp + 32 * dt + 8 * g4);
-#pragma unroll
-                        for (int g4 = 0; g4 < 4; ++g4) {
-                            o[dt][4 * g4] *= silu(bflo(gv[g4].x)); o[dt][4 * g4 + 1] *= silu(bfhi(gv[g4].x)); o[dt][4 * g4 + 2] *= silu(bflo(gv[g4].y)); o[dt][4 * g4 + 3] *= silu(bfhi(gv[g4].y)); }
+#define GRAB(dst) do { unsigned g_ = 0; if (LANEID() == 0) g_ = atomicAdd((unsigned*)ctr, 1u); dst = (unsigned)__builtin_amdgcn_readfirstlane((int)g_); } while (0)
+#define DECODE(my_, einfo_, vld_, qt_, nhalf_, causal_) do { const unsigned ui_ = (my_) - lstart; int ln_ = LANEID(); asm volatile("" : "+v"(ln_)); const int r_ = ln_ & 31; \
+                qt_ = 0; nhalf_ = 2; causal_ = false; vld_ = 1u; \
+                if (ismem) einfo_ = (ui_ * 32u + (unsigned)r_) | (3u << 16); \
+                else if (ui_ < ng) { unsigned e_i = ui_ * 32u + (unsigned)r_; vld_ = e_i < cnt ? 1u : 0u; if (!vld_) e_i = cnt - 1u; einfo_ = LIST[(size_t)lid * 8192 + e_i]; } \
+                else { qt_ = 7 - (int)(ui_ - ng); einfo_ = (unsigned)(jblk * BLK + qt_ * 32 + r_) | (3u << 16); causal_ = true; nhalf_ = qt_ >= 4 ? 2 : 1; } } while (0)
+#define LOADQ(einfo_) do { int ln_ = LANEID(); asm volatile("" : "+v"(ln_)); load_q(qf, Z + ((size_t)b * SEQ + ((einfo_) & 0xffffu)) * DIN + (ismem ? ZQM : ZQ) + h * HD, ln_ >> 5); } while (0)
+            unsigned my; GRAB(my);
+            bool have = my < lend;
+            unsigned einfo = 0, vld = 1u; int qt = 0, nhalf = 2; bool causal = false;
+            bf16x8 qf[8];
+            if (have) { DECODE(my, einfo, vld, qt, nhalf, causal); LOADQ(einfo); }
+            while (have) {
+                unsigned myn; GRAB(myn);
+                const bool haven = myn < lend;
+                unsigned einfon = 0, vldn = 1u; int qtn = 0, nhalfn = 2; bool causaln = false;
+                if (haven) DECODE(myn, einfon, vldn, qtn, nhalfn, causaln);
+                u32x4 pA[4][2], pB[4][2]; float fA, l, m2;
+                { int ln = LANEID(); asm volatile("" : "+v"(ln)); core_qk(lds, qf, causal, qt, nhalf, ln & 31, ln >> 5, pA, pB, fA, l, m2); }
+                if (haven) LOADQ(einfon);
+                f32x16 o[4];
+                { int ln = LANEID(); asm volatile("" : "+v"(ln)); core_pv(lds, pA, pB, fA, nhalf, ln & 31, ln >> 5, o); }
+                {
+                    asm volatile("" : "+v"(einfo));
+                    int ln2 = LANEID(); asm volatile("" : "+v"(ln2)); const int hh2 = ln2 >> 5;
+                    const size_t tok = (size_t)b * SEQ + (einfo & 0xffffu); const int slot = (int)((einfo >> 16) & 3u); const bool valid = vld != 0u;
+                    const float inv = 1.0f / l;
+                    if (ismem) {
+                        const bf16* gp = Z + tok * DIN + ZGM + h * HD + 4 * hh2;
+#pragma unroll
+                        for (int dt = 0; dt < 4; ++dt) {
+                            u32x2 gv[4];
+#pragma unroll
+                            for (int g4 = 0; g4 < 4; ++g4) gv[g4] = *(const u32x2*)(gp + 32 * dt + 8 * g4);
+#pragma unroll
+                            for (int g4 = 0; g4 < 4; ++g4) {
+                                o[dt][4 * g4] *= silu(bflo(gv[g4].x)); o[dt][4 * g4 + 1] *= silu(bfhi(gv[g4].x)); o[dt][4 * g4 + 2] *= silu(bflo(gv[g4].y)); o[dt][4 * g4 + 3] *= silu(bfhi(gv[g4].y)); }
+                        }
                     }
+                    bf16* rowp = ismem ? (Y + tok * DM + 1536 + h * HD) : (OP + (((size_t)slot * NTOK + tok) * NH + h) * HD);
+                    store_row_bf16(rowp, o, inv, hh2, valid);
+                    if (!ismem && valid && hh2 == 0) { f32x2_t ml = {m2, l}; MLB[((size_t)slot * NTOK + tok) * NH + h] = ml; }
                 }
-                bf16* rowp = ismem ? (Y + tok * DM + 1536 + h * HD) : (OP + (((size_t)slot * NTOK + tok) * NH + h) * HD);
-                store_row_bf16(rowp, o, inv, hh, valid);
-                if (!ismem && valid && hh == 0) { f32x2_t ml = {m2, l}; MLB[((size_t)slot * NTOK + tok) * NH + h] = ml; }
-            }
+                einfo = einfon; vld = vldn; qt = qtn; nhalf = nhalfn; causal = causaln; have = haven;
+            }
+#undef GRAB
+#undef DECODE
+#undef LOADQ
             u = lend;
         }
         __syncthreads();
     }
     xcd_barrier(bar);
 
+    for (int rep = 0; rep < (REP == 5 ? 2 : 1); ++rep)
     for (int it = bx; it < NTOK / 4; it += G) {
-        int tid5 = threadIdx.x; asm volatile("" : "+v"(tid5));
+        int tid5 = wave * 64 + LANEID(); asm volatile("" : "+v"(tid5));
         const size_t tok = (size_t)4 * it + (tid5 >> 7); const int c = tid5 & 127, h = c >> 4;
         const int blk = (int)(tok & (SEQ - 1)) >> 8, nv = blk < 3 ? blk : 3;
         f32x2_t ml[4]; u32x4 pv[4];
@@ -813,14 +893,14 @@
     }
     xcd_barrier(bar);
 
-    {
+    for (int rep = 0; rep < (REP == 6 ? 2 : 1); ++rep) {
         pg8::Gemm g{Y, WOUTT, NTOK, DM, DM}; pg8::StaticOrder S; S.init(NTOK, DM, G, bx);
         EpiResF32 E{p.x, p.out, DM};
-        pg8::gemm_phase<EpiResF32, pg8::StaticOrder, true, true>(lds, g, S, E);
+        pg8::gemm_phase<EpiResF32, pg8::StaticOrder, true, true>(lds, g, S, E, wave);
     }
     xcd_barrier(bar);
 
-    { int lane7 = threadIdx.x & 63; asm volatile("" : "+v"(lane7));
+    { int lane7 = LANEID(); asm volatile("" : "+v"(lane7));
       for (int m = gw; m < NTOK; m += NGW) rms_row_f32(p.out + (size_t)m * DM, p.final_g, lane7); }
 }
 
```

Measured after the change: 987.1 us. No clear change (-1.9%).
